# Kernel tuning notes

Measured on AMD Instinct MI355X. Metric: run time of the kernel, lower is better.

The kernel has to match this reference:

```python
"""Hybrid autoregressive decoder trunk with DEPTH interleaved layers.

Even layers use a short gated convolution mixer. Odd layers use a mixture of dilated sliding-window attentions. Every token-mixing sub-layer also carries 4 memory cross-attention heads. All head groups of a layer share one combined input projection and one output projection. Each layer is followed by a ConvFFN channel mixer. Every sub-layer is sandwich RMS-normalised, and the post-norm output is added to the residual.

Inputs:
  x          (BATCH, SEQ, D_MODEL) float32   residual stream
  mem        (BATCH, 256, D_MODEL) float32   fixed memory tokens
  positions  (BATCH, SEQ) int32              token positions for rotary
  plus learned parameters (see setup_inputs).
Output: (BATCH, SEQ, D_MODEL).
"""
import jax, jax.numpy as jnp
from jax import lax

D_MODEL = 4096
BATCH = 1
SEQ = 8192
DEPTH = 2

N_MIXERS = 2
HEAD_DIM = 128
N_GROUP_HEADS = D_MODEL // 256
GROUP_WIDTH = N_GROUP_HEADS * HEAD_DIM
DILATED_GROUPS = ((128, 1), (512, 4), (2048, 16))
BLOCK = 128
CONV_WIDTH = 3 * D_MODEL // 4
SHORT_CONV = 3
MEM_TOKENS = 256
MEM_HEADS = 4
MEM_HEAD_DIM = D_MODEL // 16
MEM_WIDTH = MEM_HEADS * MEM_HEAD_DIM
D_FF = 11008
ROPE_THETA = 10000.0
EPS = 1e-6
NEG_INF = -1e30


def rmsnorm(x, g):
    xf = x.astype(jnp.float32)
    y = xf * lax.rsqrt(jnp.mean(xf * xf, axis=-1, keepdims=True) + EPS)
    return (y * g.astype(jnp.float32)).astype(x.dtype)


def causal_dwconv3(u, w):
    up = jnp.pad(u, ((0, 0), (SHORT_CONV - 1, 0), (0, 0)))
    return w[0] * up[:, :-2] + w[1] * up[:, 1:-1] + w[2] * up[:, 2:]


def rope_tables(positions):
    half = HEAD_DIM // 2
    inv_freq = ROPE_THETA ** (-jnp.arange(half, dtype=jnp.float32) * 2.0 / HEAD_DIM)
    ang = positions.astype(jnp.float32)[..., None] * inv_freq
    return jnp.cos(ang)[:, :, None, None, :], jnp.sin(ang)[:, :, None, None, :]


def apply_rope(t, cos, sin):
    tf = t.astype(jnp.float32)
    t1, t2 = jnp.split(tf, 2, axis=-1)
    return jnp.concatenate([t1 * cos - t2 * sin, t2 * cos + t1 * sin], axis=-1).astype(t.dtype)


def memory_attend(q, mem_k, mem_v):
    B, S, _ = q.shape
    qh = q.reshape(B, S, MEM_HEADS, MEM_HEAD_DIM)
    s = jnp.einsum("bshe,bmhe->bhsm", qh, mem_k, preferred_element_type=jnp.float32) * (MEM_HEAD_DIM ** -0.5)
    p = jax.nn.softmax(s, axis=-1).astype(mem_v.dtype)
    o = jnp.einsum("bhsm,bmhe->bshe", p, mem_v)
    return o.reshape(B, S, MEM_WIDTH)


def dilated_window_attention(q, k, v, dilation, steps):
    """Causal dilated sliding window attention.

    Query t attends keys t, t-d, ..., t-steps*d. Keys are gathered by stride: the sequence is split into d residue classes t = m*d + r. Each class is a causal window of `steps` over m, swept in banded blocks (own block + previous block).

    q,k,v (B,S,H,Dh). Returns o (B,S,H,Dh) and log-sum-exp (B,S,H) in float32.
    """
    B, S, H, Dh = q.shape
    L = S // dilation
    nb = -(-L // BLOCK)
    Lp = nb * BLOCK

    def blocks(t):
        t = t.reshape(B, L, dilation, H, Dh)
        t = jnp.pad(t, ((0, 0), (0, Lp - L), (0, 0), (0, 0), (0, 0)))
        return t.reshape(B, nb, BLOCK, dilation, H, Dh)

    def with_prev(t):
        prev = jnp.pad(t, ((0, 0), (1, 0), (0, 0), (0, 0), (0, 0), (0, 0)))[:, :-1]
        return jnp.concatenate([prev, t], axis=2)

    qb = blocks(q)
    kw = with_prev(blocks(k))
    vw = with_prev(blocks(v))
    s = jnp.einsum("bnqrhe,bnkrhe->bnrhqk", qb, kw, preferred_element_type=jnp.float32) * (Dh ** -0.5)
    qi = jnp.arange(BLOCK)[:, None]
    ki = jnp.arange(2 * BLOCK)[None, :]
    back = BLOCK + qi - ki
    blk = jnp.arange(nb)[:, None, None]
    valid = (back >= 0) & (back <= steps) & ((blk > 0) | (ki >= BLOCK))
    s = jnp.where(valid[None, :, None, None], s, NEG_INF)
    m = jnp.max(s, axis=-1, keepdims=True)
    p = jnp.exp(s - m)
    den = jnp.sum(p, axis=-1, keepdims=True)
    o = jnp.einsum("bnrhqk,bnkrhe->bnqrhe", (p / den).astype(v.dtype), vw)
    lse = (m + jnp.log(den))[..., 0]
    o = o.reshape(B, Lp, dilation, H, Dh)[:, :L].reshape(B, S, H, Dh)
    lse = lse.transpose(0, 1, 4, 2, 3).reshape(B, Lp, dilation, H)[:, :L].reshape(B, S, H)
    return o, lse


def short_conv_mixer(xn, w_in, conv_w, w_out, mem_k, mem_v):
    h = xn @ w_in
    b_gate = h[..., :CONV_WIDTH]
    c_gate = h[..., CONV_WIDTH:2 * CONV_WIDTH]
    u = h[..., 2 * CONV_WIDTH:3 * CONV_WIDTH]
    q_mem = h[..., 3 * CONV_WIDTH:]
    y = b_gate * causal_dwconv3(c_gate * u, conv_w)
    y_mem = memory_attend(q_mem, mem_k, mem_v)
    return jnp.concatenate([y, y_mem], axis=-1) @ w_out


def dilated_attention_mixer(xn, w_in, w_out, cos, sin, mem_k, mem_v):
    B, S, _ = xn.shape
    n_self = len(DILATED_GROUPS) * 3 * GROUP_WIDTH
    h = xn @ w_in
    qkv = h[..., :n_self].reshape(B, S, len(DILATED_GROUPS), 3, N_GROUP_HEADS, HEAD_DIM)
    q = apply_rope(qkv[:, :, :, 0], cos, sin)
    k = apply_rope(qkv[:, :, :, 1], cos, sin)
    v = qkv[:, :, :, 2]
    outs, lses = [], []
    for g, (window, dilation) in enumerate(DILATED_GROUPS):
        o, lse = dilated_window_attention(q[:, :, g], k[:, :, g], v[:, :, g], dilation, window // dilation)
        outs.append(o)
        lses.append(lse)
    alpha = jax.nn.softmax(jnp.stack(lses, axis=0), axis=0)
    merged = jnp.sum(alpha[..., None] * jnp.stack(outs, axis=0).astype(jnp.float32), axis=0)
    merged = merged.astype(xn.dtype).reshape(B, S, GROUP_WIDTH)
    y_mem = memory_attend(h[..., n_self:], mem_k, mem_v)
    return jnp.concatenate([merged, y_mem], axis=-1) @ w_out


def conv_ffn(xn, w_gate, w_up, conv_w, w_down):
    g = causal_dwconv3(xn @ w_gate, conv_w)
    return (jax.nn.silu(g) * (xn @ w_up)) @ w_down


def setup_inputs(seed: int = 0) -> dict:
    key = jax.random.key(seed)
    ks = jax.random.split(key, 20)
    f32 = jnp.float32
    n_a = (DEPTH + 1) // 2
    n_b = DEPTH // 2

    def w(k, shape, fan_in):
        return jax.random.normal(k, shape, f32) * (fan_in ** -0.5)

    def gain(k, shape):
        return 1.0 + 0.02 * jax.random.normal(k, shape, f32)

    x = jax.random.normal(ks[0], (BATCH, SEQ, D_MODEL), f32)
    mem = jax.random.normal(ks[1], (BATCH, MEM_TOKENS, D_MODEL), f32)
    offset = jax.random.randint(ks[2], (BATCH, 1), 0, 4096, dtype=jnp.int32)
    positions = offset + jnp.arange(SEQ, dtype=jnp.int32)[None, :]
    n_attn_in = len(DILATED_GROUPS) * 3 * GROUP_WIDTH + MEM_WIDTH
    return {
        "x": x,
        "mem": mem,
        "positions": positions,
        "g_mem": gain(ks[3], (D_MODEL,)),
        "w_mem_kv": w(ks[4], (D_MODEL, 2 * MEM_WIDTH), D_MODEL),
        "g_mix_pre": gain(ks[5], (DEPTH, D_MODEL)),
        "g_mix_post": gain(ks[6], (DEPTH, D_MODEL)),
        "g_ffn_pre": gain(ks[7], (DEPTH, D_MODEL)),
        "g_ffn_post": gain(ks[8], (DEPTH, D_MODEL)),
        "w_conv_in": w(ks[9], (n_a, D_MODEL, 3 * CONV_WIDTH + MEM_WIDTH), D_MODEL),
        "conv_mix_w": w(ks[10], (n_a, SHORT_CONV, CONV_WIDTH), SHORT_CONV),
        "w_conv_out": w(ks[11], (n_a, CONV_WIDTH + MEM_WIDTH, D_MODEL), CONV_WIDTH + MEM_WIDTH),
        "w_attn_in": w(ks[12], (n_b, D_MODEL, n_attn_in), D_MODEL),
        "w_attn_out": w(ks[13], (n_b, GROUP_WIDTH + MEM_WIDTH, D_MODEL), GROUP_WIDTH + MEM_WIDTH),
        "w_ffn_gate": w(ks[14], (DEPTH, D_MODEL, D_FF), D_MODEL),
        "w_ffn_up": w(ks[15], (DEPTH, D_MODEL, D_FF), D_MODEL),
        "conv_ffn_w": w(ks[16], (DEPTH, SHORT_CONV, D_FF), SHORT_CONV),
        "w_ffn_down": w(ks[17], (DEPTH, D_FF, D_MODEL), D_FF),
    }


def reference(x, mem, positions, g_mem, w_mem_kv, g_mix_pre, g_mix_post, g_ffn_pre, g_ffn_post,
              w_conv_in, conv_mix_w, w_conv_out, w_attn_in, w_attn_out,
              w_ffn_gate, w_ffn_up, conv_ffn_w, w_ffn_down):
    B = x.shape[0]
    kv = (rmsnorm(mem, g_mem) @ w_mem_kv).reshape(B, mem.shape[1], 2, MEM_HEADS, MEM_HEAD_DIM)
    mem_k, mem_v = kv[:, :, 0], kv[:, :, 1]
    cos, sin = rope_tables(positions)
    for i in range(DEPTH):
        j = i // N_MIXERS
        xn = rmsnorm(x, g_mix_pre[i])
        if i % N_MIXERS == 0:
            y = short_conv_mixer(xn, w_conv_in[j], conv_mix_w[j], w_conv_out[j], mem_k, mem_v)
        else:
            y = dilated_attention_mixer(xn, w_attn_in[j], w_attn_out[j], cos, sin, mem_k, mem_v)
        x = x + rmsnorm(y, g_mix_post[i])
        xn = rmsnorm(x, g_ffn_pre[i])
        y = conv_ffn(xn, w_ffn_gate[i], w_ffn_up[i], conv_ffn_w[i], w_ffn_down[i])
        x = x + rmsnorm(y, g_ffn_post[i])
    return x
```

## Files before the change

kernel.hip:

```cpp
#include <hip/hip_runtime.h>
#include <cstdio>
#include <cstdint>

#define LAS __attribute__((address_space(3)))
#define GAS __attribute__((address_space(1)))
typedef unsigned short bf16_t;
typedef short bf16x8 __attribute__((ext_vector_type(8)));
typedef short s16x4 __attribute__((ext_vector_type(4)));
typedef float f32x4 __attribute__((ext_vector_type(4)));
typedef unsigned u32x4 __attribute__((ext_vector_type(4)));
typedef unsigned u32x2 __attribute__((ext_vector_type(2)));

constexpr int SEQ = 8192, DM = 4096, DFF = 11008, CW = 3072, MW = 1024, GW = 2048, NMEM = 256, NHEAD = 16, HDIM = 128;
constexpr int N_CI = 3 * CW + MW;
constexpr int N_AI = 9 * GW + MW;
constexpr int N_GU = 2 * DFF;
constexpr int K_CO = CW + MW;
constexpr int K_AO = GW + MW;
constexpr float EPS = 1e-6f;

#ifndef ONE_LAUNCH
#define ONE_LAUNCH 1
#endif
constexpr int NPHASE = 19;
#ifndef DEFER
#define DEFER 1
#endif
constexpr int D6_WD1_HI = DEFER ? 48 : 0;
constexpr int D15_WD1_HI = DEFER ? 96 : 0;
constexpr int D10_UP1_HI = 0;
constexpr int D10_GATE1 = DEFER ? 64 : 0;

constexpr size_t MiB = 1u << 20;
constexpr size_t WS_CTL = 0, CTL_ZERO_BYTES = 1 * MiB;
constexpr size_t WS_WKV = 1 * MiB;
constexpr size_t WS_WCI = WS_WKV + 16 * MiB;
constexpr size_t WS_WCO = WS_WCI + 80 * MiB;
constexpr size_t WS_WAI = WS_WCO + 32 * MiB;
constexpr size_t WS_WAO = WS_WAI + 152 * MiB;
constexpr size_t WS_WGU = WS_WAO + 24 * MiB;
constexpr size_t WS_WD  = WS_WGU + 2 * 172 * MiB;
constexpr size_t WS_XN  = WS_WD + 2 * 86 * MiB;
constexpr size_t WS_R   = WS_XN + 64 * MiB;
constexpr size_t WS_S   = WS_R + 344 * MiB;
constexpr size_t WS_MEMN = WS_S + 172 * MiB;
constexpr size_t WS_KV  = WS_MEMN + 2 * MiB;
constexpr size_t WS_COS = WS_KV + 1 * MiB;
constexpr size_t WS_SIN = WS_COS + 2 * MiB;
constexpr size_t WS_LSE = WS_SIN + 2 * MiB;
constexpr size_t WS_HALOG = WS_LSE + 2 * MiB;
constexpr size_t WS_FIRSTG = WS_HALOG + 3 * MiB;
constexpr size_t WS_FIRSTU = WS_FIRSTG + 3 * MiB;
constexpr size_t WS_XRES = WS_FIRSTU + 3 * MiB;
constexpr size_t WS_END = WS_XRES + 64 * MiB;
constexpr int CW_BAR = 4096;

constexpr int RING_BYTES = 131072;
constexpr int LDSCTL_OFF = 146432;
constexpr int LDS_BYTES = 147456;

__device__ __forceinline__ unsigned cvt_pk_bf16(float lo, float hi) { unsigned r; asm("v_cvt_pk_bf16_f32 %0, %1, %2" : "=v"(r) : "v"(lo), "v"(hi)); return r; }
__device__ __forceinline__ float bf_lo(unsigned w) { return __uint_as_float(w << 16); }
__device__ __forceinline__ float bf_hi(unsigned w) { return __uint_as_float(w & 0xffff0000u); }
__device__ __forceinline__ int fresh_lane() { int l; asm volatile("v_mbcnt_lo_u32_b32 %0, -1, 0\n\tv_mbcnt_hi_u32_b32 %0, -1, %0" : "=v"(l)); return l; }
__device__ __forceinline__ int fresh_tid() { int t = threadIdx.x; asm volatile("" : "+v"(t)); return t; }
__device__ __forceinline__ float wave_sum(float v) {
#pragma unroll
    for (int o = 1; o < 64; o <<= 1) v += __shfl_xor(v, o);
    return v;
}

__constant__ float INV_FREQ[64] = {
1.000000000e+00f, 8.659643531e-01f, 7.498942018e-01f, 6.493816376e-01f, 5.623413324e-01f, 4.869675338e-01f, 4.216965139e-01f, 3.651741147e-01f, 3.162277639e-01f, 2.738419771e-01f, 2.371373773e-01f, 2.053525001e-01f, 1.778279394e-01f, 1.539926529e-01f, 1.333521456e-01f, 1.154781953e-01f,
1.000000015e-01f, 8.659642935e-02f, 7.498942316e-02f, 6.493816525e-02f, 5.623413250e-02f, 4.869675264e-02f, 4.216964915e-02f, 3.651741147e-02f, 3.162277490e-02f, 2.738419548e-02f, 2.371373773e-02f, 2.053525113e-02f, 1.778279431e-02f, 1.539926510e-02f, 1.333521400e-02f, 1.154781971e-02f,
9.999999776e-03f, 8.659643121e-03f, 7.498942316e-03f, 6.493816152e-03f, 5.623413250e-03f, 4.869675264e-03f, 4.216964822e-03f, 3.651741194e-03f, 3.162277630e-03f, 2.738419687e-03f, 2.371373819e-03f, 2.053525066e-03f, 1.778279431e-03f, 1.539926510e-03f, 1.333521446e-03f, 1.154782018e-03f,
1.000000047e-03f, 8.659643354e-04f, 7.498941850e-04f, 6.493816036e-04f, 5.623413017e-04f, 4.869675322e-04f, 4.216965172e-04f, 3.651741135e-04f, 3.162277571e-04f, 2.738419571e-04f, 2.371373703e-04f, 2.053525095e-04f, 1.778279402e-04f, 1.539926598e-04f, 1.333521504e-04f, 1.154782003e-04f };

namespace pg8 {
constexpr int BM = 256, BK = 64, HALF = 128, HTB = HALF * BK * 2, STAGE_BYTES = 8 * HTB, NXCD = 8, WGM = 8;
__host__ __device__ __forceinline__ int lds_byte(int r, int c) { const int st = (r >> 4) * 2 + (c >> 5), rr = r & 15, cc = c & 31, ob = rr * 64 + cc * 2; return st * 1024 + (ob ^ (((ob >> 9) & 1) << 5)); }
__host__ __device__ __forceinline__ void stage_rc(int b, int& R, int& C) { const int st = b / 1024, sb = b % 1024, swz = sb ^ (((sb >> 9) & 1) << 5); R = (st >> 1) * 16 + swz / 64; C = (st & 1) * 32 + (swz % 64) / 2; }
__host__ __device__ __forceinline__ int perm32(int rho) { const int n = rho >> 4, i = rho & 15; return 8 * (i >> 2) + 4 * n + (i & 3); }

struct Unit { int pm, pn; };
struct SameTileOrder { int n;
    __device__ bool next(int i, Unit& u) const { if (i >= n) return false; u.pm = 0; u.pn = 0; return true; }
    __device__ __forceinline__ void a_ready(const Unit&) const {}
    __device__ __forceinline__ void done(const Unit&) const {} };
struct Gemm { const bf16_t* A; const bf16_t* Bt; int K, lda, ldb; };

struct StaticOrder {
    int nM, nN, nwg, G, c;
    __host__ __device__ void init(int M, int N, int G_, int c_) { nM = M / BM; nN = N / BM; nwg = nM * nN; G = G_; c = c_; }
    __host__ __device__ bool next(int i, Unit& u) const {
        const long L = (long)i * G + c; if (L >= nwg) return false;
        int wgid = (int)L; { const int q = nwg / NXCD, r = nwg % NXCD, xcd = wgid % NXCD, off = wgid / NXCD; wgid = (xcd < r ? xcd * (q + 1) : r * (q + 1) + (xcd - r) * q) + off; }
        const int nig = WGM * nN, gid = wgid / nig, fm = gid * WGM, gsz = (nM - fm) < WGM ? (nM - fm) : WGM;
        u.pm = fm + ((wgid % nig) % gsz); u.pn = (wgid % nig) / gsz; return true;
    }
    __device__ __forceinline__ void a_ready(const Unit&) const {}
    __device__ __forceinline__ void done(const Unit&) const {}
};

struct EpiStore {
    static constexpr bool PERM = true, AFTER_DRAIN = false;
    bf16_t* O; int ldc;
    __device__ __forceinline__ void operator()(const f32x4 (&acc)[2][2][4][2], const Unit& u, int wr, int wc, int fr, int fq) const {
        const int row0 = u.pm * BM + wr * 64 + fr, col0 = u.pn * BM + wc * 32 + 8 * fq;
#pragma unroll
        for (int ai = 0; ai < 2; ++ai)
#pragma unroll
            for (int m = 0; m < 4; ++m) { bf16_t* rowp = O + (size_t)(row0 + ai * HALF + m * 16) * ldc + col0;
#pragma unroll
                for (int bj = 0; bj < 2; ++bj) { const f32x4 v0 = acc[ai][bj][m][0], v1 = acc[ai][bj][m][1];
                    u32x4 w; w.x = cvt_pk_bf16(v0[0], v0[1]); w.y = cvt_pk_bf16(v0[2], v0[3]); w.z = cvt_pk_bf16(v1[0], v1[1]); w.w = cvt_pk_bf16(v1[2], v1[3]);
                    *(u32x4*)(rowp + bj * HALF) = w; } }
    }
};
struct EpiQKV {
    static constexpr bool PERM = true, AFTER_DRAIN = false;
    bf16_t* QKVL; bf16_t* QM; const float* cosT; const float* sinT;
    __device__ __forceinline__ void operator()(const f32x4 (&acc)[2][2][4][2], const Unit& u, int wr, int wc, int fr, int fq) const {
        const int colt = u.pn * BM;
        const int row0 = u.pm * BM + wr * 64 + fr;
        if (colt >= 9 * GW) {
            const int col0 = colt - 9 * GW + wc * 32 + 8 * fq;
#pragma unroll
            for (int ai = 0; ai < 2; ++ai)
#pragma unroll
                for (int m = 0; m < 4; ++m) { bf16_t* rowp = QM + (size_t)(row0 + ai * HALF + m * 16) * MW + col0;
#pragma unroll
                    for (int bj = 0; bj < 2; ++bj) { const f32x4 v0 = acc[ai][bj][m][0], v1 = acc[ai][bj][m][1];
                        u32x4 w; w.x = cvt_pk_bf16(v0[0], v0[1]); w.y = cvt_pk_bf16(v0[2], v0[3]); w.z = cvt_pk_bf16(v1[0], v1[1]); w.w = cvt_pk_bf16(v1[2], v1[3]);
                        *(u32x4*)(rowp + bj * HALF) = w; } }
        } else {
            const int g = colt / (3 * GW), rem = colt % (3 * GW), part = rem / GW, hd0 = (rem % GW) / HDIM, dsh = 2 * g, dm1 = (1 << dsh) - 1;
            bf16_t* slab0 = QKVL + (size_t)((g * 3 + part) * NHEAD + hd0) * SEQ * HDIM;
            if (part == 2) {
#pragma unroll
                for (int ai = 0; ai < 2; ++ai)
#pragma unroll
                    for (int m = 0; m < 4; ++m) { const int row = row0 + ai * HALF + m * 16; const int rp = ((row & dm1) << (13 - dsh)) + (row >> dsh);
#pragma unroll
                        for (int bj = 0; bj < 2; ++bj) { const f32x4 v0 = acc[ai][bj][m][0], v1 = acc[ai][bj][m][1];
                            u32x4 w; w.x = cvt_pk_bf16(v0[0], v0[1]); w.y = cvt_pk_bf16(v0[2], v0[3]); w.z = cvt_pk_bf16(v1[0], v1[1]); w.w = cvt_pk_bf16(v1[2], v1[3]);
                            *(u32x4*)(slab0 + ((size_t)bj * SEQ + rp) * HDIM + wc * 32 + 8 * fq) = w; } }
            } else {
                const int x0 = wc * 32 + 8 * fq, hh = x0 >> 6, d0 = x0 & 63;
#pragma unroll
                for (int ai = 0; ai < 2; ++ai)
#pragma unroll
                    for (int m = 0; m < 4; ++m) { const int row = row0 + ai * HALF + m * 16; const int rp = ((row & dm1) << (13 - dsh)) + (row >> dsh);
                        const f32x4 c0 = *(const f32x4*)(cosT + (size_t)row * 64 + d0), c1 = *(const f32x4*)(cosT + (size_t)row * 64 + d0 + 4);
                        const f32x4 s0 = *(const f32x4*)(sinT + (size_t)row * 64 + d0), s1 = *(const f32x4*)(sinT + (size_t)row * 64 + d0 + 4);
                        const f32x4 a0 = acc[ai][0][m][0], a1 = acc[ai][0][m][1], b0 = acc[ai][1][m][0], b1 = acc[ai][1][m][1];
                        const f32x4 o10 = a0 * c0 - b0 * s0, o11 = a1 * c1 - b1 * s1, o20 = b0 * c0 + a0 * s0, o21 = b1 * c1 + a1 * s1;
                        bf16_t* rowp = slab0 + ((size_t)hh * SEQ + rp) * HDIM + d0;
                        u32x4 w; w.x = cvt_pk_bf16(o10[0], o10[1]); w.y = cvt_pk_bf16(o10[2], o10[3]); w.z = cvt_pk_bf16(o11[0], o11[1]); w.w = cvt_pk_bf16(o11[2], o11[3]);
                        *(u32x4*)(rowp) = w;
                        w.x = cvt_pk_bf16(o20[0], o20[1]); w.y = cvt_pk_bf16(o20[2], o20[3]); w.z = cvt_pk_bf16(o21[0], o21[1]); w.w = cvt_pk_bf16(o21[2], o21[3]);
                        *(u32x4*)(rowp + 64) = w;
                        asm volatile("" ::: "memory"); }
            }
        }
    }
};
__device__ __forceinline__ float dpp_ror1(float v) { return __builtin_bit_cast(float, __builtin_amdgcn_update_dpp(0, __builtin_bit_cast(int, v), 0x121, 0xf, 0xf, false)); }
__device__ __forceinline__ float dpp_ror2(float v) { return __builtin_bit_cast(float, __builtin_amdgcn_update_dpp(0, __builtin_bit_cast(int, v), 0x122, 0xf, 0xf, false)); }
struct EpiFfn {
    static constexpr bool PERM = true, AFTER_DRAIN = false;
    bf16_t* ACT; const float* cw; float* HALOG; float* FIRSTG; float* FIRSTU; LAS unsigned char* xl;
    __device__ __forceinline__ void operator()(const f32x4 (&acc)[2][2][4][2], const Unit& u, int wr, int wc, int fr, int fq) const {
        const int ch0 = u.pn * 128 + wc * 32 + 8 * fq;
        LAS f32x4* hl = (LAS f32x4*)xl;
        if (fr >= 14) {
#pragma unroll
            for (int ai = 0; ai < 2; ++ai) { const int idx = ((((ai * 2 + wr) * 4 + wc) * 2 + (fr - 14)) * 4 + fq) * 2; hl[idx] = acc[ai][0][3][0]; hl[idx + 1] = acc[ai][0][3][1]; }
        }
        float w0[8], w1[8], w2[8];
        { const f32x4 a0 = *(const f32x4*)(cw + ch0), a1 = *(const f32x4*)(cw + ch0 + 4), b0 = *(const f32x4*)(cw + DFF + ch0), b1 = *(const f32x4*)(cw + DFF + ch0 + 4), c0 = *(const f32x4*)(cw + 2 * DFF + ch0), c1 = *(const f32x4*)(cw + 2 * DFF + ch0 + 4);
#pragma unroll
          for (int i = 0; i < 4; ++i) { w0[i] = a0[i]; w0[4 + i] = a1[i]; w1[i] = b0[i]; w1[4 + i] = b1[i]; w2[i] = c0[i]; w2[4 + i] = c1[i]; } }
        asm volatile("s_waitcnt lgkmcnt(0)" ::: "memory"); __builtin_amdgcn_s_barrier(); asm volatile("" ::: "memory");
#pragma unroll
        for (int ai = 0; ai < 2; ++ai) {
            const bool ext = (wr == 0 && ai == 0);
            float x14[8], x15[8];
            if (ext) {
#pragma unroll
                for (int i = 0; i < 8; ++i) { x14[i] = 0.f; x15[i] = 0.f; }
            } else {
                const int sai = (wr == 1) ? ai : 0, swr = (wr == 1) ? 0 : 1;
                const int b = ((((sai * 2 + swr) * 4 + wc) * 2) * 4 + fq) * 2;
                const f32x4 p0 = hl[b], p1 = hl[b + 1], q0 = hl[b + 8], q1 = hl[b + 9];
#pragma unroll
                for (int i = 0; i < 4; ++i) { x14[i] = p0[i]; x14[4 + i] = p1[i]; x15[i] = q0[i]; x15[4 + i] = q1[i]; }
            }
            float r1p[8], r2p[8];
#pragma unroll
            for (int i = 0; i < 8; ++i) { r1p[i] = x15[i]; r2p[i] = (fr == 0) ? x14[i] : x15[i]; }
#pragma unroll
            for (int m = 0; m < 4; ++m) {
                float cur[8], up[8], o[8];
#pragma unroll
                for (int i = 0; i < 4; ++i) { cur[i] = acc[ai][0][m][0][i]; cur[4 + i] = acc[ai][0][m][1][i]; up[i] = acc[ai][1][m][0][i]; up[4 + i] = acc[ai][1][m][1][i]; }
                const int row = u.pm * BM + ai * HALF + wr * 64 + m * 16 + fr;
#pragma unroll
                for (int i = 0; i < 8; ++i) {
                    const float r1 = dpp_ror1(cur[i]), r2 = dpp_ror2(cur[i]);
                    const float p1 = (fr >= 1) ? r1 : r1p[i], p2 = (fr >= 2) ? r2 : r2p[i];
                    const float g = w0[i] * p2 + w1[i] * p1 + w2[i] * cur[i];
                    o[i] = g * __builtin_amdgcn_rcpf(1.0f + __builtin_amdgcn_exp2f(-1.4426950408889634f * g)) * up[i];
                    r1p[i] = r1; r2p[i] = r2;
                }
                const bool first2 = ext && m == 0 && fr < 2 && u.pm > 0;
                if (!first2) {
                    u32x4 w; w.x = cvt_pk_bf16(o[0], o[1]); w.y = cvt_pk_bf16(o[2], o[3]); w.z = cvt_pk_bf16(o[4], o[5]); w.w = cvt_pk_bf16(o[6], o[7]);
                    *(u32x4*)(ACT + (size_t)row * DFF + ch0) = w;
                } else {
                    float* fg = FIRSTG + (size_t)(u.pm * 2 + fr) * DFF + ch0; float* fu = FIRSTU + (size_t)(u.pm * 2 + fr) * DFF + ch0;
                    *(f32x4*)fg = acc[ai][0][m][0]; *(f32x4*)(fg + 4) = acc[ai][0][m][1]; *(f32x4*)fu = acc[ai][1][m][0]; *(f32x4*)(fu + 4) = acc[ai][1][m][1];
                }
                if (ai == 1 && wr == 1 && m == 3 && fr >= 14) { float* hg = HALOG + (size_t)(u.pm * 2 + fr - 14) * DFF + ch0; *(f32x4*)hg = acc[ai][0][m][0]; *(f32x4*)(hg + 4) = acc[ai][0][m][1]; }
            }
        }
    }
};

template <class Epi, class Sched, bool ALIGN_EPI>
__device__ __forceinline__ void gemm_phase(LAS unsigned char* lds, const Gemm g, const Sched& S, const Epi& E) {
    const int tid = fresh_tid(), wid = __builtin_amdgcn_readfirstlane(tid >> 6), lane = tid & 63, wr = wid >> 2, wc = wid & 3, fr = lane & 15, fq = lane >> 4;
    const int K = g.K, nt = K / BK;
    unsigned voffA[2], voffB[2];
#pragma unroll
    for (int i = 0; i < 2; ++i) { int R, C; stage_rc(tid * 16 + i * 8192, R, C); const int Rb = Epi::PERM ? ((R & ~31) + perm32(R & 31)) : R;
        voffA[i] = (unsigned)(R * g.lda + C) * 2u; voffB[i] = (unsigned)(Rb * g.ldb + C) * 2u; }
    const size_t kstep = (size_t)(BK * 2);
    const size_t hstepA = (size_t)HALF * g.lda * 2, hstepB = (size_t)HALF * g.ldb * 2;
    const size_t tstepA = 2 * hstepA, tstepB = 2 * hstepB;
    const unsigned ldsw = (unsigned)wid * 1024u;
    const int aoff = lds_byte(wr * 64 + fr, fq * 8), boff = lds_byte(wc * 32 + fr, fq * 8);
#define PG8_SA(b, h) (((b) * 2 + (h)) * HTB)
#define PG8_SB(b, h) ((4 + (b) * 2 + (h)) * HTB)
#define PG8_STAGE(bufoff, gbase, voff) do { _Pragma("unroll") for (int _i = 0; _i < 2; ++_i) \
        __builtin_amdgcn_global_load_lds((const unsigned*)((const char*)(gbase) + (voff)[_i]), (LAS unsigned*)(lds + (bufoff) + ldsw + _i * 8192), 16, 0, 0); } while (0)
#define PG8_LDA(dst, b, h) do { _Pragma("unroll") for (int m = 0; m < 4; ++m) _Pragma("unroll") for (int k = 0; k < 2; ++k) dst[m][k] = *(const LAS bf16x8*)(lds + PG8_SA(b, h) + aoff + m * 2048 + k * 1024); } while (0)
#define PG8_LDB(dst, b, h) do { _Pragma("unroll") for (int n = 0; n < 2; ++n) _Pragma("unroll") for (int k = 0; k < 2; ++k) dst[n][k] = *(const LAS bf16x8*)(lds + PG8_SB(b, h) + boff + n * 2048 + k * 1024); } while (0)
#define PG8_MMA(ai, bj, At, Bt) do { __builtin_amdgcn_s_setprio(1); _Pragma("unroll") for (int m = 0; m < 4; ++m) _Pragma("unroll") for (int n = 0; n < 2; ++n) _Pragma("unroll") for (int k = 0; k < 2; ++k) \
        acc[ai][bj][m][n] = __builtin_amdgcn_mfma_f32_16x16x32_bf16(Bt[n][k], At[m][k], acc[ai][bj][m][n], 0, 0, 0); __builtin_amdgcn_s_setprio(0); } while (0)
#define PG8_WAIT_V(n) asm volatile("s_waitcnt vmcnt(" #n ")" ::: "memory")
#define PG8_WAIT_L(n) asm volatile("s_waitcnt lgkmcnt(" #n ")" ::: "memory")
#define PG8_BAR __builtin_amdgcn_s_barrier()
#define PG8_SCHED __builtin_amdgcn_sched_barrier(0)
    Unit cur, nxt; int ui = 0;
    if (!S.next(0, cur)) return;
    f32x4 acc[2][2][4][2];
#pragma unroll
    for (int a = 0; a < 2; ++a)
#pragma unroll
        for (int b = 0; b < 2; ++b)
#pragma unroll
            for (int m = 0; m < 4; ++m)
#pragma unroll
                for (int n = 0; n < 2; ++n) acc[a][b][m][n] = (f32x4){0.f, 0.f, 0.f, 0.f};
    bf16x8 At[4][2], B0[2][2], B1[2][2];
    const char* cA = (const char*)g.A + (size_t)cur.pm * tstepA; const char* cB = (const char*)g.Bt + (size_t)cur.pn * tstepB;
    S.a_ready(cur);
    PG8_STAGE(PG8_SB(0, 0), cB, voffB); PG8_STAGE(PG8_SB(0, 1), cB + hstepB, voffB); PG8_STAGE(PG8_SA(0, 0), cA, voffA); PG8_STAGE(PG8_SA(0, 1), cA + hstepA, voffA);
    if (wr == 1) PG8_BAR;
    PG8_WAIT_V(2); PG8_BAR;
    PG8_STAGE(PG8_SB(1, 0), cB + kstep, voffB); PG8_STAGE(PG8_SA(1, 0), cA + kstep, voffA); PG8_STAGE(PG8_SB(1, 1), cB + hstepB + kstep, voffB);
    PG8_WAIT_V(6); PG8_BAR;
    for (;;) {
        const bool has_next = S.next(ui + 1, nxt);
        const char* nA = has_next ? (const char*)g.A + (size_t)nxt.pm * tstepA : cA; const char* nB = has_next ? (const char*)g.Bt + (size_t)nxt.pn * tstepB : cB;
        for (int t = 0; t < nt; t += 2) {
            const bool last = (t == nt - 2);
            const char* a1 = cA + (size_t)(t + 1) * kstep;
            const char* a2 = last ? nA : cA + (size_t)(t + 2) * kstep; const char* b2 = last ? nB : cB + (size_t)(t + 2) * kstep;
            const char* a3 = a2 + kstep; const char* b3 = b2 + kstep;
            if (last && has_next) S.a_ready(nxt);
            PG8_LDB(B0, 0, 0); PG8_LDB(B1, 0, 1); PG8_SCHED; PG8_LDA(At, 0, 0); PG8_STAGE(PG8_SA(1, 1), a1 + hstepA, voffA);
            PG8_WAIT_V(8); PG8_WAIT_L(0); PG8_BAR; PG8_MMA(0, 0, At, B0); PG8_MMA(0, 1, At, B1); PG8_BAR; PG8_SCHED;
            PG8_LDA(At, 0, 1); PG8_STAGE(PG8_SB(0, 0), b2, voffB); PG8_STAGE(PG8_SB(0, 1), b2 + hstepB, voffB); PG8_STAGE(PG8_SA(0, 0), a2, voffA);
            PG8_WAIT_V(8); PG8_WAIT_L(0); PG8_BAR; PG8_MMA(1, 0, At, B0); PG8_MMA(1, 1, At, B1); PG8_BAR; PG8_SCHED;
            PG8_LDB(B0, 1, 0); PG8_LDB(B1, 1, 1); PG8_SCHED; PG8_LDA(At, 1, 0); PG8_STAGE(PG8_SA(0, 1), a2 + hstepA, voffA);
            PG8_WAIT_V(8); PG8_WAIT_L(0); PG8_BAR; PG8_MMA(0, 0, At, B0); PG8_MMA(0, 1, At, B1); PG8_BAR; PG8_SCHED;
            PG8_LDA(At, 1, 1); PG8_STAGE(PG8_SB(1, 0), b3, voffB); PG8_STAGE(PG8_SB(1, 1), b3 + hstepB, voffB); PG8_STAGE(PG8_SA(1, 0), a3, voffA);
            PG8_WAIT_V(8); PG8_WAIT_L(0); PG8_BAR; PG8_MMA(1, 0, At, B0); PG8_MMA(1, 1, At, B1); PG8_BAR; PG8_SCHED;
        }
        if constexpr (ALIGN_EPI) { if (wr == 0) PG8_BAR; }
        E(acc, cur, wr, wc, fr, fq); S.done(cur);
        if (!has_next) break;
#pragma unroll
        for (int a = 0; a < 2; ++a)
#pragma unroll
            for (int b = 0; b < 2; ++b)
#pragma unroll
                for (int m = 0; m < 4; ++m)
#pragma unroll
                    for (int n = 0; n < 2; ++n) acc[a][b][m][n] = (f32x4){0.f, 0.f, 0.f, 0.f};
        cur = nxt; cA = nA; cB = nB; ++ui;
        if constexpr (ALIGN_EPI) { if (wr == 1) PG8_BAR; }
    }
    PG8_WAIT_V(0);
    if constexpr (!ALIGN_EPI) { if (wr == 0) PG8_BAR; }
    PG8_BAR;
#undef PG8_SA
#undef PG8_SB
#undef PG8_STAGE
#undef PG8_LDA
#undef PG8_LDB
#undef PG8_MMA
#undef PG8_WAIT_V
#undef PG8_WAIT_L
#undef PG8_BAR
#undef PG8_SCHED
}
}

#define XB_TMO      128
#define XB_XCNT(j)  (256  + 64 * (j))
#define XB_XSUB(j)  (1280 + 64 * (j))
#define XB_XGEN(j)  (2304 + 64 * (j))
#define XB_TOP      3328
#define XB_TOPGEN   3392
#define XCD_BAR_WORDS 3456
#define XB_SPIN_CAP (1u << 18)
__device__ __forceinline__ unsigned xb_ld(unsigned* p)              { return __hip_atomic_load(p, __ATOMIC_RELAXED, __HIP_MEMORY_SCOPE_AGENT); }
__device__ __forceinline__ unsigned xb_add(unsigned* p, unsigned v) { return __hip_atomic_fetch_add(p, v, __ATOMIC_RELAXED, __HIP_MEMORY_SCOPE_AGENT); }
__device__ __forceinline__ unsigned xb_xcc_id() { return (unsigned)__builtin_amdgcn_s_getreg((3 << 11) | 20) & 0xFu; }
#define XB_SPIN(cond, bar) do { unsigned _sp = 0; while (cond) { __builtin_amdgcn_s_sleep(1); \
    if ((++_sp & 255u) == 0u) { if (xb_ld(&(bar)[XB_TMO])) break; if (_sp > XB_SPIN_CAP) { atomicAdd(&(bar)[XB_TMO], 1u); break; } } } } while (0)
struct XcdBarrier { unsigned* bar; unsigned x; volatile LAS unsigned* st; };
__device__ __forceinline__ XcdBarrier xcd_barrier_post(unsigned* bar, volatile LAS unsigned* st) {
    XcdBarrier b; b.bar = bar; b.x = xb_xcc_id(); b.st = st;
    if (threadIdx.x == 0) (void)xb_add(&bar[XB_XCNT(b.x)], 1u);
    return b;
}
__device__ __forceinline__ void xcd_barrier_complete(unsigned* bar, unsigned x, unsigned& nloc, unsigned& nx) {
    const unsigned G = gridDim.x * gridDim.y * gridDim.z;
    unsigned sum, cnt, mine, sp = 0u;
    for (;;) {
        sum = 0u; cnt = 0u; mine = 0u;
#pragma unroll
        for (unsigned j = 0; j < 16; ++j) { const unsigned c = xb_ld(&bar[XB_XCNT(j)]); sum += c; cnt += (c > 0u) ? 1u : 0u; mine = (j == x) ? c : mine; }
        if (sum == G) break;
        __builtin_amdgcn_s_sleep(1);
        if ((++sp & 255u) == 0u) { if (xb_ld(&bar[XB_TMO])) break; if (sp > XB_SPIN_CAP) { atomicAdd(&bar[XB_TMO], 1u); break; } }
    }
    nloc = mine > 0u ? mine : 1u; nx = cnt > 0u ? cnt : 1u;
}
__device__ __forceinline__ void xcd_barrier(const XcdBarrier& b) {
    asm volatile("s_waitcnt vmcnt(0)" ::: "memory");
    __syncthreads();
    if (threadIdx.x == 0) {
        unsigned* bar = b.bar;
        __builtin_amdgcn_s_waitcnt(0);
        unsigned nloc = b.st[0], nx = b.st[1];
        if (nloc == 0u) { xcd_barrier_complete(bar, b.x, nloc, nx); b.st[0] = nloc; b.st[1] = nx; }
        const unsigned old = xb_add(&bar[XB_XSUB(b.x)], 1u);
        const unsigned gen = old / nloc;
        if (old + 1u == (gen + 1u) * nloc) {
            __builtin_amdgcn_fence(__ATOMIC_RELEASE, "agent");
            asm volatile("s_waitcnt vmcnt(0)" ::: "memory");
            const unsigned og = xb_add(&bar[XB_TOP], 1u);
            const unsigned tg = og / nx;
            if (og + 1u == (tg + 1u) * nx) xb_add(&bar[XB_TOPGEN], 1u);
            else XB_SPIN(xb_ld(&bar[XB_TOPGEN]) == tg, bar);
            __builtin_amdgcn_fence(__ATOMIC_ACQUIRE, "agent");
            xb_add(&bar[XB_XGEN(b.x)], 1u);
            asm volatile("s_waitcnt vmcnt(0)" ::: "memory");
        } else {
            XB_SPIN(xb_ld(&bar[XB_XGEN(b.x)]) == gen, bar);
            __builtin_amdgcn_fence(__ATOMIC_ACQUIRE, "agent");
            asm volatile("s_waitcnt vmcnt(0)" ::: "memory");
        }
    }
    __syncthreads();
}

template <int MODE  >
__device__ __forceinline__ void cvt_matrix(const float* W, int K, int N, bf16_t* WT, int row_off, LAS float* scr, int gw, int ngw, int, int kb_lo = 0, int kb_hi = -1) {
    const int lane = fresh_lane();
    if (kb_hi < 0) kb_hi = K / 64;
    const int nblk = N / 32, nitems = (kb_hi - kb_lo) * nblk;
    for (int item = gw; item < nitems; item += ngw) {
        const int kb = kb_lo + item / nblk, nb = item % nblk, k0 = 64 * kb, n0 = 32 * nb;
#pragma unroll 8
        for (int i = 0; i < 32; ++i) { const int kk = 2 * i + (lane >> 5); scr[kk * 33 + (lane & 31)] = W[(size_t)(k0 + kk) * N + n0 + (lane & 31)]; }
        asm volatile("s_waitcnt lgkmcnt(0)" ::: "memory");
        int d0 = n0;
        if (MODE == 1) { if (n0 < 9 * GW && (n0 % (3 * GW)) < 2 * GW) d0 = (n0 & ~0xC0) | ((n0 & 0x40) << 1) | ((n0 & 0x80) >> 1); }
        if (MODE == 2) d0 = (n0 >> 7) * 256 + (n0 & 127);
        if (MODE == 3) d0 = (n0 >> 7) * 256 + 128 + (n0 & 127);
        const int c = lane & 7;
#pragma unroll
        for (int j = 0; j < 4; ++j) { const int n = (lane >> 3) + 8 * j; const LAS float* s = scr + (8 * c) * 33 + n;
            u32x4 o; o.x = cvt_pk_bf16(s[0 * 33], s[1 * 33]); o.y = cvt_pk_bf16(s[2 * 33], s[3 * 33]); o.z = cvt_pk_bf16(s[4 * 33], s[5 * 33]); o.w = cvt_pk_bf16(s[6 * 33], s[7 * 33]);
            *(u32x4*)(WT + (size_t)(row_off + d0 + n) * K + k0 + 8 * c) = o; }
        asm volatile("s_waitcnt lgkmcnt(0)" ::: "memory");
    }
}
template <int MODE>
__device__ __forceinline__ void cvt_matrix2(const float* W, int K, int N, bf16_t* WT, LAS unsigned char* scr, int gw, int ngw, int kb_lo, int kb_hi) {
    constexpr int P = 144;
    const int lane = fresh_lane(), l16 = lane & 15, g4 = lane >> 4, q = l16 >> 2, p = l16 & 3;
    const int nblk = N / 64, nitems = (kb_hi - kb_lo) * nblk;
    const unsigned tra = (unsigned)(size_t)scr + (unsigned)((8 * g4 + q) * P + p * 8);
    if (gw >= nitems) return;
    f32x4 vn[16];
    { const int kb = kb_lo + gw / nblk, nb = gw % nblk; const float* src = W + (size_t)(64 * kb + g4) * N + 64 * nb + l16 * 4;
#pragma unroll
      for (int i = 0; i < 16; ++i) vn[i] = *(const f32x4*)(src + (size_t)(4 * i) * N); }
    for (int item = gw; item < nitems; item += ngw) {
        const int kb = kb_lo + item / nblk, nb = item % nblk, k0 = 64 * kb, n0 = 64 * nb;
        f32x4 v[16];
#pragma unroll
        for (int i = 0; i < 16; ++i) v[i] = vn[i];
        if (item + ngw < nitems) {
            const int it2 = item + ngw, kb2 = kb_lo + it2 / nblk, nb2 = it2 % nblk; const float* src = W + (size_t)(64 * kb2 + g4) * N + 64 * nb2 + l16 * 4;
#pragma unroll
            for (int i = 0; i < 16; ++i) vn[i] = *(const f32x4*)(src + (size_t)(4 * i) * N);
        }
#pragma unroll
        for (int i = 0; i < 16; ++i) { u32x2 w; w.x = cvt_pk_bf16(v[i].x, v[i].y); w.y = cvt_pk_bf16(v[i].z, v[i].w); *(LAS u32x2*)(scr + (4 * i + g4) * P + l16 * 8) = w; }
        asm volatile("s_waitcnt lgkmcnt(0)" ::: "memory");
        int d0 = n0;
        if (MODE == 1) { if (n0 < 9 * GW && (n0 % (3 * GW)) < 2 * GW) d0 = (n0 & ~0xC0) | ((n0 & 0x40) << 1) | ((n0 & 0x80) >> 1); }
        if (MODE == 2) d0 = (n0 >> 7) * 256 + (n0 & 127);
        if (MODE == 3) d0 = (n0 >> 7) * 256 + 128 + (n0 & 127);
        bf16_t* dst = WT + (size_t)(d0 + l16) * K + k0 + 8 * g4;
#define TRRD(dst_, off) asm volatile("ds_read_b64_tr_b16 %0, %1 offset:%2" : "=&v"(dst_) : "v"(tra), "i"(off) : "memory")
#define CVT_OUT(nbk, h) do { s16x4 lo_, hi_; TRRD(lo_, (32 * (h)) * P + (nbk) * 32); TRRD(hi_, (32 * (h) + 4) * P + (nbk) * 32); asm volatile("s_waitcnt lgkmcnt(0)" ::: "memory"); \
        *(bf16x8*)(dst + (size_t)(16 * (nbk)) * K + 32 * (h)) = (bf16x8){lo_[0], lo_[1], lo_[2], lo_[3], hi_[0], hi_[1], hi_[2], hi_[3]}; } while (0)
        CVT_OUT(0, 0); CVT_OUT(0, 1); CVT_OUT(1, 0); CVT_OUT(1, 1); CVT_OUT(2, 0); CVT_OUT(2, 1); CVT_OUT(3, 0); CVT_OUT(3, 1);
#undef CVT_OUT
#undef TRRD
        asm volatile("s_waitcnt lgkmcnt(0)" ::: "memory");
    }
}
__device__ __forceinline__ void rms_row_to_bf16(const float* xrow, const float* g, bf16_t* orow, int) {
    const int lane = fresh_lane();
    const f32x4* xr = (const f32x4*)xrow + lane;
    f32x4 v[16]; float s = 0.f;
#pragma unroll
    for (int j = 0; j < 16; ++j) { v[j] = xr[64 * j]; s += (v[j].x * v[j].x + v[j].y * v[j].y) + (v[j].z * v[j].z + v[j].w * v[j].w); }
    const float rstd = 1.0f / sqrtf(wave_sum(s) * (1.f / DM) + EPS);
    const f32x4* gr = (const f32x4*)g + lane; u32x2* o8 = (u32x2*)orow + lane;
#pragma unroll
    for (int j = 0; j < 16; ++j) { const f32x4 gv = gr[64 * j]; u32x2 w; w.x = cvt_pk_bf16(v[j].x * rstd * gv.x, v[j].y * rstd * gv.y); w.y = cvt_pk_bf16(v[j].z * rstd * gv.z, v[j].w * rstd * gv.w); o8[64 * j] = w; }
}
template <bool SRC_F32, bool DST_F32, bool HAS_XN>
__device__ __forceinline__ void norm_res_row(const void* xsrc, const bf16_t* yrow, const float* gpost, const float* gpre, void* xout, bf16_t* xn) {
    const int lane = fresh_lane();
    const u32x2* yr = (const u32x2*)yrow + lane; f32x4 y[16]; float s = 0.f;
#pragma unroll
    for (int j = 0; j < 16; ++j) { const u32x2 w = yr[64 * j]; y[j] = (f32x4){bf_lo(w.x), bf_hi(w.x), bf_lo(w.y), bf_hi(w.y)}; s += (y[j].x * y[j].x + y[j].y * y[j].y) + (y[j].z * y[j].z + y[j].w * y[j].w); }
    const float rstd = 1.0f / sqrtf(wave_sum(s) * (1.f / DM) + EPS);
    const f32x4* gp = (const f32x4*)gpost + lane; float s2 = 0.f;
#pragma unroll
    for (int j = 0; j < 16; ++j) { f32x4 xv;
        if (SRC_F32) xv = ((const f32x4*)xsrc + lane)[64 * j]; else { const u32x2 w = ((const u32x2*)xsrc + lane)[64 * j]; xv = (f32x4){bf_lo(w.x), bf_hi(w.x), bf_lo(w.y), bf_hi(w.y)}; }
        const f32x4 gv = gp[64 * j]; y[j] = xv + y[j] * rstd * gv;
        if (DST_F32) ((f32x4*)xout + lane)[64 * j] = y[j];
        else { u32x2 w; w.x = cvt_pk_bf16(y[j].x, y[j].y); w.y = cvt_pk_bf16(y[j].z, y[j].w); ((u32x2*)xout + lane)[64 * j] = w; y[j] = (f32x4){bf_lo(w.x), bf_hi(w.x), bf_lo(w.y), bf_hi(w.y)}; }
        s2 += (y[j].x * y[j].x + y[j].y * y[j].y) + (y[j].z * y[j].z + y[j].w * y[j].w); }
    if (HAS_XN) {
        const float rstd2 = 1.0f / sqrtf(wave_sum(s2) * (1.f / DM) + EPS);
        const f32x4* gr = (const f32x4*)gpre + lane; u32x2* o8 = (u32x2*)xn + lane;
#pragma unroll
        for (int j = 0; j < 16; ++j) { const f32x4 gv = gr[64 * j]; u32x2 w; w.x = cvt_pk_bf16(y[j].x * rstd2 * gv.x, y[j].y * rstd2 * gv.y); w.y = cvt_pk_bf16(y[j].z * rstd2 * gv.z, y[j].w * rstd2 * gv.w); o8[64 * j] = w; }
    }
}
__device__ __forceinline__ void unpack8(const u32x4 w, float (&f)[8]) { f[0] = bf_lo(w.x); f[1] = bf_hi(w.x); f[2] = bf_lo(w.y); f[3] = bf_hi(w.y); f[4] = bf_lo(w.z); f[5] = bf_hi(w.z); f[6] = bf_lo(w.w); f[7] = bf_hi(w.w); }
__device__ __forceinline__ u32x4 pack8f(const float (&f)[8]) { u32x4 w; w.x = cvt_pk_bf16(f[0], f[1]); w.y = cvt_pk_bf16(f[2], f[3]); w.z = cvt_pk_bf16(f[4], f[5]); w.w = cvt_pk_bf16(f[6], f[7]); return w; }

__device__ __forceinline__ void conv_gate_phase(const bf16_t* H, const float* cw  , bf16_t* A2  , int gtid, int nthreads) {
    constexpr int RB = 32, NCG = CW / 8, NIT = (SEQ / RB) * NCG;
    asm volatile("" : "+v"(gtid));
    for (int it = gtid; it < NIT; it += nthreads) {
        const int cg = it % NCG, rb = it / NCG, c0 = cg * 8, t0 = rb * RB;
        float w0[8], w1[8], w2[8], m2[8], m1[8];
#pragma unroll
        for (int i = 0; i < 8; ++i) { w0[i] = cw[c0 + i]; w1[i] = cw[CW + c0 + i]; w2[i] = cw[2 * CW + c0 + i]; m2[i] = 0.f; m1[i] = 0.f; }
        if (t0 >= 2) {
            float a[8], b[8];
            unpack8(*(const u32x4*)(H + (size_t)(t0 - 2) * N_CI + CW + c0), a); unpack8(*(const u32x4*)(H + (size_t)(t0 - 2) * N_CI + 2 * CW + c0), b);
#pragma unroll
            for (int i = 0; i < 8; ++i) m2[i] = a[i] * b[i];
            unpack8(*(const u32x4*)(H + (size_t)(t0 - 1) * N_CI + CW + c0), a); unpack8(*(const u32x4*)(H + (size_t)(t0 - 1) * N_CI + 2 * CW + c0), b);
#pragma unroll
            for (int i = 0; i < 8; ++i) m1[i] = a[i] * b[i];
        }
#pragma unroll 4
        for (int r = 0; r < RB; ++r) {
            const bf16_t* hr = H + (size_t)(t0 + r) * N_CI + c0;
            float bg[8], cgt[8], uu[8], o[8];
            unpack8(*(const u32x4*)(hr), bg); unpack8(*(const u32x4*)(hr + CW), cgt); unpack8(*(const u32x4*)(hr + 2 * CW), uu);
#pragma unroll
            for (int i = 0; i < 8; ++i) { const float cu = cgt[i] * uu[i]; o[i] = bg[i] * (w0[i] * m2[i] + w1[i] * m1[i] + w2[i] * cu); m2[i] = m1[i]; m1[i] = cu; }
            *(u32x4*)(A2 + (size_t)(t0 + r) * K_CO + c0) = pack8f(o);
        }
    }
}
__device__ __forceinline__ void ffn_fix_phase(const float* HALOG, const float* FIRSTG, const float* FIRSTU, const float* cw, bf16_t* ACT, int gtid, int nthreads) {
    constexpr int NC4 = DFF / 4, NIT = 31 * NC4;
    asm volatile("" : "+v"(gtid));
    for (int it = gtid; it < NIT; it += nthreads) {
        const int pm = 1 + it / NC4, c = (it % NC4) * 4;
        const f32x4 gm2 = *(const f32x4*)(HALOG + (size_t)((pm - 1) * 2 + 0) * DFF + c), gm1 = *(const f32x4*)(HALOG + (size_t)((pm - 1) * 2 + 1) * DFF + c);
        const f32x4 g0 = *(const f32x4*)(FIRSTG + (size_t)(pm * 2 + 0) * DFF + c), g1 = *(const f32x4*)(FIRSTG + (size_t)(pm * 2 + 1) * DFF + c);
        const f32x4 u0 = *(const f32x4*)(FIRSTU + (size_t)(pm * 2 + 0) * DFF + c), u1 = *(const f32x4*)(FIRSTU + (size_t)(pm * 2 + 1) * DFF + c);
        const f32x4 w0 = *(const f32x4*)(cw + c), w1 = *(const f32x4*)(cw + DFF + c), w2 = *(const f32x4*)(cw + 2 * DFF + c);
        float o0[4], o1[4];
#pragma unroll
        for (int i = 0; i < 4; ++i) { const float a = w0[i] * gm2[i] + w1[i] * gm1[i] + w2[i] * g0[i], b = w0[i] * gm1[i] + w1[i] * g0[i] + w2[i] * g1[i];
            o0[i] = a / (1.0f + __expf(-a)) * u0[i]; o1[i] = b / (1.0f + __expf(-b)) * u1[i]; }
        u32x2 w; w.x = cvt_pk_bf16(o0[0], o0[1]); w.y = cvt_pk_bf16(o0[2], o0[3]); *(u32x2*)(ACT + (size_t)(256 * pm) * DFF + c) = w;
        w.x = cvt_pk_bf16(o1[0], o1[1]); w.y = cvt_pk_bf16(o1[2], o1[3]); *(u32x2*)(ACT + (size_t)(256 * pm + 1) * DFF + c) = w;
    }
}
__device__ __forceinline__ void merge_phase(const bf16_t* OG  , const float* LSE  , bf16_t* A2  , int gtid, int nthreads) {
    constexpr int NIT = SEQ * (GW / 8);
    asm volatile("" : "+v"(gtid));
    for (int it = gtid; it < NIT; it += nthreads) {
        const int ch = it % (GW / 8), t = it / (GW / 8), hd = ch >> 4, d8 = (ch & 15) * 8;
        const int r0 = t, r1 = (t & 3) * (SEQ / 4) + (t >> 2), r2 = (t & 15) * (SEQ / 16) + (t >> 4);
        const float l0 = LSE[(size_t)(0 * 16 + hd) * SEQ + r0], l1 = LSE[(size_t)(1 * 16 + hd) * SEQ + r1], l2 = LSE[(size_t)(2 * 16 + hd) * SEQ + r2];
        const float mx = fmaxf(l0, fmaxf(l1, l2));
        const float e0 = __expf(l0 - mx), e1 = __expf(l1 - mx), e2 = __expf(l2 - mx), inv = 1.0f / (e0 + e1 + e2);
        float a[8], b[8], c[8], o[8];
        unpack8(*(const u32x4*)(OG + ((size_t)(0 * 16 + hd) * SEQ + r0) * HDIM + d8), a); unpack8(*(const u32x4*)(OG + ((size_t)(1 * 16 + hd) * SEQ + r1) * HDIM + d8), b); unpack8(*(const u32x4*)(OG + ((size_t)(2 * 16 + hd) * SEQ + r2) * HDIM + d8), c);
#pragma unroll
        for (int i = 0; i < 8; ++i) o[i] = (e0 * a[i] + e1 * b[i] + e2 * c[i]) * inv;
        *(u32x4*)(A2 + (size_t)t * K_AO + ch * 8) = pack8f(o);
    }
}

template <int HD, int STR>
__device__ __forceinline__ void attn_load_tile(LAS unsigned char* dst, const bf16_t* src, long stride, int valid_from, int tid) {
    constexpr int CPR = HD / 8, PER = 256 * CPR / 512;
    u32x4 v[PER];
#pragma unroll
    for (int j = 0; j < PER; ++j) { const int idx = tid + 512 * j, row = idx / CPR, ch = idx % CPR;
        v[j] = (u32x4){0u, 0u, 0u, 0u}; if (row >= valid_from) v[j] = *(const u32x4*)(src + (long)row * stride + ch * 8); }
#pragma unroll
    for (int j = 0; j < PER; ++j) { const int idx = tid + 512 * j, row = idx / CPR, ch = idx % CPR; *(LAS u32x4*)(dst + row * STR + ch * 16) = v[j]; }
}
template <int HD, int NT, bool DIL>
__device__ __forceinline__ void attn_unit(LAS unsigned char* lds, const bf16_t* Qp, long qstride, const bf16_t* Kp, const bf16_t* Vp, long kvstride, int valid_from,
                                          bf16_t* Op, long ostride, float* lsep, float scale) {
    constexpr int KSTR = HD * 2 + 16, VSTR = HD * 2 + 32, NC = (NT + 1) / 2, NDT = HD / 16, NQC = HD / 32;
    constexpr bool BOTH = (256 * KSTR + 256 * VSTR) <= LDSCTL_OFF;
    const int tid = fresh_tid(), w = __builtin_amdgcn_readfirstlane(tid >> 6), lane = tid & 63, lq = lane & 15, g4 = lane >> 4;
    LAS unsigned char* Kl = lds; LAS unsigned char* Vl = BOTH ? lds + 256 * KSTR : lds;
    __syncthreads();
    attn_load_tile<HD, KSTR>(Kl, Kp, kvstride, valid_from, tid);
    if (BOTH) attn_load_tile<HD, VSTR>(Vl, Vp, kvstride, valid_from, tid);
    bf16x8 qf[NQC];
#pragma unroll
    for (int c = 0; c < NQC; ++c) qf[c] = *(const bf16x8*)(Qp + (long)(16 * w + lq) * qstride + 32 * c + 8 * g4);
    __syncthreads();
    const int jt0 = DIL ? w : 0;
    f32x4 s[NT];
#pragma unroll
    for (int j = 0; j < NT; ++j) { s[j] = (f32x4){0.f, 0.f, 0.f, 0.f}; const LAS unsigned char* kr = Kl + (16 * (jt0 + j) + lq) * KSTR + 16 * g4;
#pragma unroll
        for (int c = 0; c < NQC; ++c) { const bf16x8 kf = *(const LAS bf16x8*)(kr + 64 * c); s[j] = __builtin_amdgcn_mfma_f32_16x16x32_bf16(kf, qf[c], s[j], 0, 0, 0); } }
    if (!BOTH) { __syncthreads(); attn_load_tile<HD, VSTR>(Vl, Vp, kvstride, valid_from, tid); }
    const float NEG = -__builtin_inff();
    float mx = NEG;
    const int qi = 16 * w + lq;
#pragma unroll
    for (int j = 0; j < NT; ++j)
#pragma unroll
        for (int e = 0; e < 4; ++e) { if (DIL) { const int kr = 16 * (jt0 + j) + 4 * g4 + e; const bool ok = (kr >= qi) && (kr <= qi + 128) && (kr >= valid_from); s[j][e] = ok ? s[j][e] : NEG; } mx = fmaxf(mx, s[j][e]); }
    mx = fmaxf(mx, __shfl_xor(mx, 16)); mx = fmaxf(mx, __shfl_xor(mx, 32));
    const float c2 = scale * 1.4426950408889634f, mb = -mx * c2; float sum = 0.f;
#pragma unroll
    for (int j = 0; j < NT; ++j)
#pragma unroll
        for (int e = 0; e < 4; ++e) { const float p = __builtin_amdgcn_exp2f(fmaf(s[j][e], c2, mb)); s[j][e] = p; sum += p; }
    sum += __shfl_xor(sum, 16); sum += __shfl_xor(sum, 32);
    const float inv = 1.0f / sum;
    bf16x8 pf[NC];
#pragma unroll
    for (int cc = 0; cc < NC; ++cc) { u32x4 wv; wv.x = cvt_pk_bf16(s[2 * cc][0], s[2 * cc][1]); wv.y = cvt_pk_bf16(s[2 * cc][2], s[2 * cc][3]);
        if (2 * cc + 1 < NT) { wv.z = cvt_pk_bf16(s[(2 * cc + 1) % NT][0], s[(2 * cc + 1) % NT][1]); wv.w = cvt_pk_bf16(s[(2 * cc + 1) % NT][2], s[(2 * cc + 1) % NT][3]); } else { wv.z = 0u; wv.w = 0u; }
        pf[cc] = __builtin_bit_cast(bf16x8, wv); }
    if (!BOTH) __syncthreads();
    f32x4 o[NDT];
#pragma unroll
    for (int dt = 0; dt < NDT; ++dt) o[dt] = (f32x4){0.f, 0.f, 0.f, 0.f};
    const unsigned vbase = (unsigned)(size_t)Vl + (unsigned)((16 * jt0 + 4 * g4 + (lq >> 2)) * VSTR + (lq & 3) * 8);
#pragma unroll
    for (int cc = 0; cc < NC; ++cc) {
        const unsigned va = vbase + (unsigned)(cc * 32 * VSTR);
        constexpr int T1OFF = 16 * VSTR;
        const bool has1 = (2 * cc + 1 < NT);
#pragma unroll
        for (int d4 = 0; d4 < NDT; d4 += 4) {
            s16x4 a0, a1, a2, a3, b0, b1, b2, b3;
#define TRRD(dst, addr, off) asm volatile("ds_read_b64_tr_b16 %0, %1 offset:%2" : "=&v"(dst) : "v"(addr), "i"(off) : "memory")
            if (has1) {
                TRRD(a0, va, (d4 + 0) * 32); TRRD(b0, va, (d4 + 0) * 32 + T1OFF); TRRD(a1, va, (d4 + 1) * 32); TRRD(b1, va, (d4 + 1) * 32 + T1OFF);
                TRRD(a2, va, (d4 + 2) * 32); TRRD(b2, va, (d4 + 2) * 32 + T1OFF); TRRD(a3, va, (d4 + 3) * 32); TRRD(b3, va, (d4 + 3) * 32 + T1OFF);
            } else {
                TRRD(a0, va, (d4 + 0) * 32); TRRD(b0, va, (d4 + 0) * 32); TRRD(a1, va, (d4 + 1) * 32); TRRD(b1, va, (d4 + 1) * 32);
                TRRD(a2, va, (d4 + 2) * 32); TRRD(b2, va, (d4 + 2) * 32); TRRD(a3, va, (d4 + 3) * 32); TRRD(b3, va, (d4 + 3) * 32);
            }
#undef TRRD
            asm volatile("s_waitcnt lgkmcnt(0)" ::: "memory"); __builtin_amdgcn_sched_barrier(0);
            o[d4 + 0] = __builtin_amdgcn_mfma_f32_16x16x32_bf16((bf16x8){a0[0], a0[1], a0[2], a0[3], b0[0], b0[1], b0[2], b0[3]}, pf[cc], o[d4 + 0], 0, 0, 0);
            o[d4 + 1] = __builtin_amdgcn_mfma_f32_16x16x32_bf16((bf16x8){a1[0], a1[1], a1[2], a1[3], b1[0], b1[1], b1[2], b1[3]}, pf[cc], o[d4 + 1], 0, 0, 0);
            o[d4 + 2] = __builtin_amdgcn_mfma_f32_16x16x32_bf16((bf16x8){a2[0], a2[1], a2[2], a2[3], b2[0], b2[1], b2[2], b2[3]}, pf[cc], o[d4 + 2], 0, 0, 0);
            o[d4 + 3] = __builtin_amdgcn_mfma_f32_16x16x32_bf16((bf16x8){a3[0], a3[1], a3[2], a3[3], b3[0], b3[1], b3[2], b3[3]}, pf[cc], o[d4 + 3], 0, 0, 0);
        }
    }
    bf16_t* orow = Op + (long)qi * ostride + 4 * g4;
#pragma unroll
    for (int dt = 0; dt < NDT; ++dt) { u32x2 wv; wv.x = cvt_pk_bf16(o[dt][0] * inv, o[dt][1] * inv); wv.y = cvt_pk_bf16(o[dt][2] * inv, o[dt][3] * inv); *(u32x2*)(orow + 16 * dt) = wv; }
    if (lsep && g4 == 0) lsep[qi] = mx * scale + __logf(sum);
}


__device__ __forceinline__ void attn_dil_unit(LAS unsigned char* lds, const bf16_t* Qs, const bf16_t* Ks, const bf16_t* Vs, int valid_from, bf16_t* Os, float* lsep, float scale) {
    constexpr int NT = 9, NC = 5, NDT = 8;
    const int tid = fresh_tid(), w = __builtin_amdgcn_readfirstlane(tid >> 6), lane = tid & 63, lq = lane & 15, g4 = lane >> 4;
    LAS unsigned char* Kl = lds; LAS unsigned char* Vl = lds + 65536;
    __syncthreads();
#pragma unroll
    for (int i = 0; i < 8; ++i) { const int row = 32 * w + 4 * i + g4;
        __builtin_amdgcn_global_load_lds((const unsigned*)(Ks + (size_t)row * HDIM + ((lq ^ (row & 15)) << 3)), (LAS unsigned*)(Kl + (w * 8 + i) * 1024), 16, 0, 0);
        __builtin_amdgcn_global_load_lds((const unsigned*)(Vs + (size_t)row * HDIM + ((lq ^ ((row & 7) << 1)) << 3)), (LAS unsigned*)(Vl + (w * 8 + i) * 1024), 16, 0, 0); }
    bf16x8 qf[4];
#pragma unroll
    for (int c = 0; c < 4; ++c) qf[c] = *(const bf16x8*)(Qs + (size_t)(16 * w + lq) * HDIM + 32 * c + 8 * g4);
    asm volatile("s_waitcnt vmcnt(0)" ::: "memory");
    __syncthreads();
    f32x4 s[NT];
    { unsigned ko[4];
#pragma unroll
      for (int c = 0; c < 4; ++c) ko[c] = (unsigned)(((4 * c + g4) ^ lq) << 4);
      const LAS unsigned char* kb = Kl + (16 * w + lq) * 256;
#pragma unroll
      for (int j = 0; j < NT; ++j) { s[j] = (f32x4){0.f, 0.f, 0.f, 0.f};
#pragma unroll
        for (int c = 0; c < 4; ++c) { const bf16x8 kf = *(const LAS bf16x8*)(kb + j * 4096 + ko[c]); s[j] = __builtin_amdgcn_mfma_f32_16x16x32_bf16(kf, qf[c], s[j], 0, 0, 0); } } }
    const float NEG = -__builtin_inff();
    float mx = NEG;
    const int qi = 16 * w + lq;
#pragma unroll
    for (int j = 0; j < NT; ++j)
#pragma unroll
        for (int e = 0; e < 4; ++e) { const int kr = 16 * (w + j) + 4 * g4 + e; const bool ok = (kr >= qi) && (kr <= qi + 128) && (kr >= valid_from); s[j][e] = ok ? s[j][e] : NEG; mx = fmaxf(mx, s[j][e]); }
    mx = fmaxf(mx, __shfl_xor(mx, 16)); mx = fmaxf(mx, __shfl_xor(mx, 32));
    const float c2 = scale * 1.4426950408889634f, mb = -mx * c2; float sum = 0.f;
#pragma unroll
    for (int j = 0; j < NT; ++j)
#pragma unroll
        for (int e = 0; e < 4; ++e) { const float p = __builtin_amdgcn_exp2f(fmaf(s[j][e], c2, mb)); s[j][e] = p; sum += p; }
    sum += __shfl_xor(sum, 16); sum += __shfl_xor(sum, 32);
    const float inv = 1.0f / sum;
    bf16x8 pf[NC];
#pragma unroll
    for (int cc = 0; cc < NC; ++cc) { u32x4 wv; wv.x = cvt_pk_bf16(s[2 * cc][0], s[2 * cc][1]); wv.y = cvt_pk_bf16(s[2 * cc][2], s[2 * cc][3]);
        if (2 * cc + 1 < NT) { wv.z = cvt_pk_bf16(s[(2 * cc + 1) % NT][0], s[(2 * cc + 1) % NT][1]); wv.w = cvt_pk_bf16(s[(2 * cc + 1) % NT][2], s[(2 * cc + 1) % NT][3]); } else { wv.z = 0u; wv.w = 0u; }
        pf[cc] = __builtin_bit_cast(bf16x8, wv); }
    f32x4 o[NDT];
#pragma unroll
    for (int dt = 0; dt < NDT; ++dt) o[dt] = (f32x4){0.f, 0.f, 0.f, 0.f};
    const int q4 = lq >> 2, p4 = lq & 3, kx = ((4 * g4 + q4) & 7) << 5;
    const unsigned vb = (unsigned)(size_t)Vl + (unsigned)((16 * w + 4 * g4 + q4) * 256 + ((p4 >> 1) << 4) + ((p4 & 1) << 3));
    unsigned va[NDT];
#pragma unroll
    for (int dt = 0; dt < NDT; ++dt) va[dt] = vb + (unsigned)((dt << 5) ^ kx);
#define TRRD(dst, addr, off) asm volatile("ds_read_b64_tr_b16 %0, %1 offset:%2" : "=&v"(dst) : "v"(addr), "i"(off) : "memory")
#pragma unroll
    for (int cc = 0; cc < NC; ++cc) {
        const int o0 = cc * 32 * 256, o1 = (2 * cc + 1 < NT) ? o0 + 16 * 256 : o0;
#pragma unroll
        for (int d4 = 0; d4 < NDT; d4 += 4) {
            s16x4 a0, a1, a2, a3, b0, b1, b2, b3;
            if (cc == 0) { TRRD(a0, va[d4 + 0], 0 * 8192); TRRD(b0, va[d4 + 0], 0 * 8192 + 4096); TRRD(a1, va[d4 + 1], 0 * 8192); TRRD(b1, va[d4 + 1], 0 * 8192 + 4096); TRRD(a2, va[d4 + 2], 0 * 8192); TRRD(b2, va[d4 + 2], 0 * 8192 + 4096); TRRD(a3, va[d4 + 3], 0 * 8192); TRRD(b3, va[d4 + 3], 0 * 8192 + 4096); }
            if (cc == 1) { TRRD(a0, va[d4 + 0], 1 * 8192); TRRD(b0, va[d4 + 0], 1 * 8192 + 4096); TRRD(a1, va[d4 + 1], 1 * 8192); TRRD(b1, va[d4 + 1], 1 * 8192 + 4096); TRRD(a2, va[d4 + 2], 1 * 8192); TRRD(b2, va[d4 + 2], 1 * 8192 + 4096); TRRD(a3, va[d4 + 3], 1 * 8192); TRRD(b3, va[d4 + 3], 1 * 8192 + 4096); }
            if (cc == 2) { TRRD(a0, va[d4 + 0], 2 * 8192); TRRD(b0, va[d4 + 0], 2 * 8192 + 4096); TRRD(a1, va[d4 + 1], 2 * 8192); TRRD(b1, va[d4 + 1], 2 * 8192 + 4096); TRRD(a2, va[d4 + 2], 2 * 8192); TRRD(b2, va[d4 + 2], 2 * 8192 + 4096); TRRD(a3, va[d4 + 3], 2 * 8192); TRRD(b3, va[d4 + 3], 2 * 8192 + 4096); }
            if (cc == 3) { TRRD(a0, va[d4 + 0], 3 * 8192); TRRD(b0, va[d4 + 0], 3 * 8192 + 4096); TRRD(a1, va[d4 + 1], 3 * 8192); TRRD(b1, va[d4 + 1], 3 * 8192 + 4096); TRRD(a2, va[d4 + 2], 3 * 8192); TRRD(b2, va[d4 + 2], 3 * 8192 + 4096); TRRD(a3, va[d4 + 3], 3 * 8192); TRRD(b3, va[d4 + 3], 3 * 8192 + 4096); }
            if (cc == 4) { TRRD(a0, va[d4 + 0], 4 * 8192); TRRD(b0, va[d4 + 0], 4 * 8192); TRRD(a1, va[d4 + 1], 4 * 8192); TRRD(b1, va[d4 + 1], 4 * 8192); TRRD(a2, va[d4 + 2], 4 * 8192); TRRD(b2, va[d4 + 2], 4 * 8192); TRRD(a3, va[d4 + 3], 4 * 8192); TRRD(b3, va[d4 + 3], 4 * 8192); }
            (void)o0; (void)o1;
            asm volatile("s_waitcnt lgkmcnt(0)" ::: "memory"); __builtin_amdgcn_sched_barrier(0);
            o[d4 + 0] = __builtin_amdgcn_mfma_f32_16x16x32_bf16((bf16x8){a0[0], a0[1], a0[2], a0[3], b0[0], b0[1], b0[2], b0[3]}, pf[cc], o[d4 + 0], 0, 0, 0);
            o[d4 + 1] = __builtin_amdgcn_mfma_f32_16x16x32_bf16((bf16x8){a1[0], a1[1], a1[2], a1[3], b1[0], b1[1], b1[2], b1[3]}, pf[cc], o[d4 + 1], 0, 0, 0);
            o[d4 + 2] = __builtin_amdgcn_mfma_f32_16x16x32_bf16((bf16x8){a2[0], a2[1], a2[2], a2[3], b2[0], b2[1], b2[2], b2[3]}, pf[cc], o[d4 + 2], 0, 0, 0);
            o[d4 + 3] = __builtin_amdgcn_mfma_f32_16x16x32_bf16((bf16x8){a3[0], a3[1], a3[2], a3[3], b3[0], b3[1], b3[2], b3[3]}, pf[cc], o[d4 + 3], 0, 0, 0);
        }
    }
#undef TRRD
    bf16_t* orow = Os + (size_t)qi * HDIM + 4 * g4;
#pragma unroll
    for (int dt = 0; dt < NDT; ++dt) { u32x2 wv; wv.x = cvt_pk_bf16(o[dt][0] * inv, o[dt][1] * inv); wv.y = cvt_pk_bf16(o[dt][2] * inv, o[dt][3] * inv); *(u32x2*)(orow + 16 * dt) = wv; }
    if (g4 == 0) lsep[qi] = mx * scale + __logf(sum);
}

struct Args {
    const float* x; const float* mem; const int* pos; const float* g_mem; const float* w_mem_kv; const float* g_mix_pre; const float* g_mix_post; const float* g_ffn_pre; const float* g_ffn_post;
    const float* w_conv_in; const float* conv_mix_w; const float* w_conv_out; const float* w_attn_in; const float* w_attn_out; const float* w_ffn_gate; const float* w_ffn_up; const float* conv_ffn_w; const float* w_ffn_down;
    float* out; unsigned char* ws; int ph_lo, ph_hi;
};

__global__ void __launch_bounds__(512, 2) fwd_kernel(Args a) {
    extern __shared__ __attribute__((aligned(16))) unsigned char lds_raw[];
    LAS unsigned char* lds = (LAS unsigned char*)lds_raw;
    volatile LAS unsigned* MISC = (volatile LAS unsigned*)(lds + LDSCTL_OFF);
    const int tid = threadIdx.x, lane = tid & 63, wave = __builtin_amdgcn_readfirstlane(tid >> 6);
    const int G = gridDim.x, bx = blockIdx.x;
    const int gtid = bx * 512 + tid, nthreads = G * 512, gw = bx * 8 + wave, ngw = G * 8;
    unsigned char* ws = a.ws;
    unsigned* ctl = (unsigned*)(ws + WS_CTL);
    bf16_t* WKV = (bf16_t*)(ws + WS_WKV); bf16_t* WCI = (bf16_t*)(ws + WS_WCI); bf16_t* WCO = (bf16_t*)(ws + WS_WCO); bf16_t* WAI = (bf16_t*)(ws + WS_WAI); bf16_t* WAO = (bf16_t*)(ws + WS_WAO);
    bf16_t* WGU = (bf16_t*)(ws + WS_WGU); bf16_t* WD = (bf16_t*)(ws + WS_WD);
    bf16_t* XN = (bf16_t*)(ws + WS_XN); bf16_t* H = (bf16_t*)(ws + WS_R); bf16_t* GU = (bf16_t*)(ws + WS_R); bf16_t* Y = (bf16_t*)(ws + WS_R);
    bf16_t* QKVL = (bf16_t*)(ws + WS_R); bf16_t* QM = (bf16_t*)(ws + WS_R + 288 * MiB);
    bf16_t* ACT = (bf16_t*)(ws + WS_S); bf16_t* A2 = (bf16_t*)(ws + WS_S); bf16_t* OG = (bf16_t*)(ws + WS_S + 64 * MiB);
    bf16_t* MEMN = (bf16_t*)(ws + WS_MEMN); bf16_t* KV = (bf16_t*)(ws + WS_KV); float* COS = (float*)(ws + WS_COS); float* SIN = (float*)(ws + WS_SIN); float* LSE = (float*)(ws + WS_LSE);
    bf16_t* XRES = (bf16_t*)(ws + WS_XRES);
    float* HALOG = (float*)(ws + WS_HALOG); float* FIRSTG = (float*)(ws + WS_FIRSTG); float* FIRSTU = (float*)(ws + WS_FIRSTU);

    for (int u = tid; u < (LDS_BYTES - LDSCTL_OFF) / 4; u += 512) ((LAS unsigned*)(lds + LDSCTL_OFF))[u] = 0u;
    __syncthreads();
    XcdBarrier bar; bar.bar = ctl + CW_BAR; bar.x = 0; bar.st = nullptr;
    if (ONE_LAUNCH) bar = xcd_barrier_post(ctl + CW_BAR, MISC + 8);
    const int lo = a.ph_lo, hi = a.ph_hi;
#define IN(k) (lo <= (k) && (k) < hi)
#define SEAM(k) do { if (IN(k) && IN((k) + 1)) xcd_barrier(bar); } while (0)
    constexpr size_t SZ_GU = (size_t)N_GU * DM, SZ_D = (size_t)DM * DFF;

    if (IN(0)) {
        LAS float* scr = (LAS float*)(lds + wave * 16384);
        cvt_matrix<0>(a.w_mem_kv, DM, 2 * MW, WKV, 0, scr, gw, ngw, lane);
        for (int m = gw; m < NMEM; m += ngw) rms_row_to_bf16(a.mem + (size_t)m * DM, a.g_mem, MEMN + (size_t)m * DM, lane);
        for (int m = gw; m < SEQ; m += ngw) rms_row_to_bf16(a.x + (size_t)m * DM, a.g_mix_pre, XN + (size_t)m * DM, lane);
        for (int idx = gtid; idx < SEQ * 64; idx += nthreads) { const int t = idx >> 6, i = idx & 63;
            const float ang = (float)a.pos[t] * INV_FREQ[i];
            const double kq = rint((double)ang * 0.15915494309189535); double r = fma(-kq, 6.283185307179586, (double)ang); r = fma(-kq, 2.4492935982947064e-16, r);
            const float rf = (float)r; COS[idx] = cosf(rf); SIN[idx] = sinf(rf); }
    }
    SEAM(0);
    if (IN(1)) {
        if (bx < 8) {
            pg8::Gemm g{MEMN, WKV, DM, DM, DM}; pg8::StaticOrder S; S.init(NMEM, 2 * MW, 8, bx);
            pg8::EpiStore E{KV, 2 * MW};
            pg8::gemm_phase<pg8::EpiStore, pg8::StaticOrder, true>(lds, g, S, E);
        } else {
            LAS float* scr = (LAS float*)(lds + wave * 16384);
            const int cw_ = (bx - 8) * 8 + wave, ncw = (G - 8) * 8;
            cvt_matrix<0>(a.w_conv_in, DM, N_CI, WCI, 0, scr, cw_, ncw, lane);
            cvt_matrix<0>(a.w_conv_out, K_CO, DM, WCO, 0, scr, cw_, ncw, lane);
            cvt_matrix<2>(a.w_ffn_gate, DM, DFF, WGU, 0, scr, cw_, ncw, lane);
            cvt_matrix<3>(a.w_ffn_up, DM, DFF, WGU, 0, scr, cw_, ncw, lane);
            cvt_matrix<0>(a.w_ffn_down, DFF, DM, WD, 0, scr, cw_, ncw, lane);
            cvt_matrix<1>(a.w_attn_in, DM, N_AI, WAI, 0, scr, cw_, ncw, lane);
            cvt_matrix<0>(a.w_attn_out, K_AO, DM, WAO, 0, scr, cw_, ncw, lane);
            cvt_matrix<2>(a.w_ffn_gate + SZ_D, DM, DFF, WGU + SZ_GU, 0, scr, cw_, ncw, lane, D10_GATE1, 64);
            cvt_matrix<3>(a.w_ffn_up + SZ_D, DM, DFF, WGU + SZ_GU, 0, scr, cw_, ncw, lane, D10_UP1_HI, 64);
            cvt_matrix<0>(a.w_ffn_down + SZ_D, DFF, DM, WD + SZ_D, 0, scr, cw_, ncw, lane, D15_WD1_HI, 172);
        }
    }
    SEAM(1);
    if (IN(2)) {
        pg8::Gemm g{XN, WCI, DM, DM, DM}; pg8::StaticOrder S; S.init(SEQ, N_CI, G, bx);
        pg8::EpiStore E{H, N_CI};
        pg8::gemm_phase<pg8::EpiStore, pg8::StaticOrder, true>(lds, g, S, E);
    }
    SEAM(2);
    if (IN(3)) {
        for (int u = bx; u < 4 * (SEQ / 128); u += G) { const int hd = u / (SEQ / 128), qb = u % (SEQ / 128);
            attn_unit<256, 16, false>(lds, H + (size_t)(128 * qb) * N_CI + 3 * CW + 256 * hd, N_CI, KV + 256 * hd, KV + MW + 256 * hd, 2 * MW, 0,
                                      A2 + (size_t)(128 * qb) * K_CO + CW + 256 * hd, K_CO, nullptr, 0.0625f); }
        conv_gate_phase(H, a.conv_mix_w, A2, gtid, nthreads);
    }
    SEAM(3);
    if (IN(4)) {
        pg8::Gemm g{A2, WCO, K_CO, K_CO, K_CO}; pg8::StaticOrder S; S.init(SEQ, DM, G, bx);
        pg8::EpiStore E{Y, DM};
        pg8::gemm_phase<pg8::EpiStore, pg8::StaticOrder, true>(lds, g, S, E);
    }
    SEAM(4);
    if (IN(5)) { for (int m = gw; m < SEQ; m += ngw) norm_res_row<true, false, true>(a.x + (size_t)m * DM, Y + (size_t)m * DM, a.g_mix_post, a.g_ffn_pre, XRES + (size_t)m * DM, XN + (size_t)m * DM); }
    SEAM(5);
    if (IN(6)) {
        pg8::Gemm g{XN, WGU, DM, DM, DM}; pg8::StaticOrder S; S.init(SEQ, N_GU, G, bx);
        pg8::EpiFfn E{ACT, a.conv_ffn_w, HALOG, FIRSTG, FIRSTU, lds + RING_BYTES};
        pg8::gemm_phase<pg8::EpiFfn, pg8::StaticOrder, true>(lds, g, S, E);
        if (DEFER && bx >= 192) cvt_matrix2<0>(a.w_ffn_down + SZ_D, DFF, DM, WD + SZ_D, lds + wave * 9216, (bx - 192) * 8 + wave, (G - 192) * 8, 0, D6_WD1_HI);
    }
    SEAM(6);
    if (IN(7)) ffn_fix_phase(HALOG, FIRSTG, FIRSTU, a.conv_ffn_w, ACT, gtid, nthreads);
    SEAM(7);
    if (IN(8)) {
        pg8::Gemm g{ACT, WD, DFF, DFF, DFF}; pg8::StaticOrder S; S.init(SEQ, DM, G, bx);
        pg8::EpiStore E{Y, DM};
        pg8::gemm_phase<pg8::EpiStore, pg8::StaticOrder, true>(lds, g, S, E);
    }
    SEAM(8);
    if (IN(9)) { for (int m = gw; m < SEQ; m += ngw) norm_res_row<false, false, true>(XRES + (size_t)m * DM, Y + (size_t)m * DM, a.g_ffn_post, a.g_mix_pre + DM, XRES + (size_t)m * DM, XN + (size_t)m * DM); }
    SEAM(9);
    if (IN(10)) {
        pg8::Gemm g{XN, WAI, DM, DM, DM}; pg8::StaticOrder S; S.init(SEQ, N_AI, G, bx);
        pg8::EpiQKV E{QKVL, QM, COS, SIN};
        pg8::gemm_phase<pg8::EpiQKV, pg8::StaticOrder, true>(lds, g, S, E);
        if (DEFER && bx >= 128) { cvt_matrix2<2>(a.w_ffn_gate + SZ_D, DM, DFF, WGU + SZ_GU, lds + wave * 9216, (bx - 128) * 8 + wave, (G - 128) * 8, 0, D10_GATE1);
                                  cvt_matrix2<3>(a.w_ffn_up + SZ_D, DM, DFF, WGU + SZ_GU, lds + wave * 9216, (bx - 128) * 8 + wave, (G - 128) * 8, 0, D10_UP1_HI); }
    }
    SEAM(10);
    if (IN(11)) {
        const int per = (3 * 16 * 64 + G - 1) / G;
        for (int k = 0; k < per; ++k) {
            const int u = bx * per + k; if (u >= 3 * 16 * 64) break;
            const int grp = u >> 10, rem = u & 1023, hd = rem >> 6, blk = rem & 63;
            const int dsh = 2 * grp, nbr = 64 >> dsh, r = blk / nbr, nb = blk % nbr;
            const size_t rowq = (size_t)r * (SEQ >> dsh) + 128 * nb;
            const bf16_t* qs = QKVL + ((size_t)((grp * 3 + 0) * NHEAD + hd) * SEQ + rowq) * HDIM;
            const bf16_t* ks = QKVL + ((size_t)((grp * 3 + 1) * NHEAD + hd) * SEQ + rowq) * HDIM - 128 * HDIM;
            const bf16_t* vs = QKVL + ((size_t)((grp * 3 + 2) * NHEAD + hd) * SEQ + rowq) * HDIM - 128 * HDIM;
            attn_dil_unit(lds, qs, ks, vs, nb == 0 ? 128 : 0, OG + ((size_t)(grp * NHEAD + hd) * SEQ + rowq) * HDIM, LSE + (size_t)(grp * NHEAD + hd) * SEQ + rowq, 0.08838834764831845f);
        }
        for (int u = bx; u < 4 * (SEQ / 128); u += G) { const int hd = u / (SEQ / 128), qb = u % (SEQ / 128);
            attn_unit<256, 16, false>(lds, QM + (size_t)(128 * qb) * MW + 256 * hd, MW, KV + 256 * hd, KV + MW + 256 * hd, 2 * MW, 0,
                                      A2 + (size_t)(128 * qb) * K_AO + GW + 256 * hd, K_AO, nullptr, 0.0625f); }
    }
    SEAM(11);
    if (IN(12)) merge_phase(OG, LSE, A2, gtid, nthreads);
    SEAM(12);
    if (IN(13)) {
        pg8::Gemm g{A2, WAO, K_AO, K_AO, K_AO}; pg8::StaticOrder S; S.init(SEQ, DM, G, bx);
        pg8::EpiStore E{Y, DM};
        pg8::gemm_phase<pg8::EpiStore, pg8::StaticOrder, true>(lds, g, S, E);
    }
    SEAM(13);
    if (IN(14)) { for (int m = gw; m < SEQ; m += ngw) norm_res_row<false, false, true>(XRES + (size_t)m * DM, Y + (size_t)m * DM, a.g_mix_post + DM, a.g_ffn_pre + DM, XRES + (size_t)m * DM, XN + (size_t)m * DM); }
    SEAM(14);
    if (IN(15)) {
        pg8::Gemm g{XN, WGU + SZ_GU, DM, DM, DM}; pg8::StaticOrder S; S.init(SEQ, N_GU, G, bx);
        pg8::EpiFfn E{ACT, a.conv_ffn_w + 3 * DFF, HALOG, FIRSTG, FIRSTU, lds + RING_BYTES};
        pg8::gemm_phase<pg8::EpiFfn, pg8::StaticOrder, true>(lds, g, S, E);
        if (DEFER && bx >= 192) cvt_matrix2<0>(a.w_ffn_down + SZ_D, DFF, DM, WD + SZ_D, lds + wave * 9216, (bx - 192) * 8 + wave, (G - 192) * 8, D6_WD1_HI, D15_WD1_HI);
    }
    SEAM(15);
    if (IN(16)) ffn_fix_phase(HALOG, FIRSTG, FIRSTU, a.conv_ffn_w + 3 * DFF, ACT, gtid, nthreads);
    SEAM(16);
    if (IN(17)) {
        pg8::Gemm g{ACT, WD + SZ_D, DFF, DFF, DFF}; pg8::StaticOrder S; S.init(SEQ, DM, G, bx);
        pg8::EpiStore E{Y, DM};
        pg8::gemm_phase<pg8::EpiStore, pg8::StaticOrder, true>(lds, g, S, E);
    }
    SEAM(17);
    if (IN(18)) { for (int m = gw; m < SEQ; m += ngw) norm_res_row<false, true, false>(XRES + (size_t)m * DM, Y + (size_t)m * DM, a.g_ffn_post + DM, nullptr, a.out + (size_t)m * DM, nullptr); }

#ifdef PROBE
    xcd_barrier(bar);
#if PROBE == 1
    { LAS float* scr = (LAS float*)(lds + wave * 16384);
      if (bx >= 8) { const int cw_ = (bx - 8) * 8 + wave, ncw = (G - 8) * 8;
            cvt_matrix<0>(a.w_conv_in, DM, N_CI, WCI, 0, scr, cw_, ncw, lane);
            cvt_matrix<0>(a.w_conv_out, K_CO, DM, WCO, 0, scr, cw_, ncw, lane);
            cvt_matrix<2>(a.w_ffn_gate, DM, DFF, WGU, 0, scr, cw_, ncw, lane);
            cvt_matrix<3>(a.w_ffn_up, DM, DFF, WGU, 0, scr, cw_, ncw, lane);
            cvt_matrix<0>(a.w_ffn_down, DFF, DM, WD, 0, scr, cw_, ncw, lane);
            cvt_matrix<1>(a.w_attn_in, DM, N_AI, WAI, 0, scr, cw_, ncw, lane);
            cvt_matrix<0>(a.w_attn_out, K_AO, DM, WAO, 0, scr, cw_, ncw, lane);
            cvt_matrix<2>(a.w_ffn_gate + SZ_D, DM, DFF, WGU + SZ_GU, 0, scr, cw_, ncw, lane);
            cvt_matrix<3>(a.w_ffn_up + SZ_D, DM, DFF, WGU + SZ_GU, 0, scr, cw_, ncw, lane);
            cvt_matrix<0>(a.w_ffn_down + SZ_D, DFF, DM, WD + SZ_D, 0, scr, cw_, ncw, lane); } }
#elif PROBE == 8
    { pg8::Gemm g{ACT, WD, DFF, DFF, DFF}; pg8::StaticOrder S; S.init(SEQ, DM, G, bx);
      pg8::EpiStore E{Y, DM};
      pg8::gemm_phase<pg8::EpiStore, pg8::StaticOrder, true>(lds, g, S, E); }
#elif PROBE == 4
    { pg8::Gemm g{A2, WCO, K_CO, K_CO, K_CO}; pg8::StaticOrder S; S.init(SEQ, DM, G, bx);
      pg8::EpiStore E{Y, DM};
      pg8::gemm_phase<pg8::EpiStore, pg8::StaticOrder, true>(lds, g, S, E); }
#elif PROBE == 40
    { pg8::Gemm g{A2, WCO, K_CO, K_CO, K_CO}; pg8::SameTileOrder S; S.n = 2;
      pg8::EpiStore E{Y, DM};
      pg8::gemm_phase<pg8::EpiStore, pg8::SameTileOrder, true>(lds, g, S, E); }
#elif PROBE == 6
    { pg8::Gemm g{XN, WGU, DM, DM, DM}; pg8::StaticOrder S; S.init(SEQ, N_GU, G, bx);
      pg8::EpiFfn E{ACT, a.conv_ffn_w, HALOG, FIRSTG, FIRSTU, lds + RING_BYTES};
      pg8::gemm_phase<pg8::EpiFfn, pg8::StaticOrder, true>(lds, g, S, E); }
#elif PROBE == 5
    { float* scratch_x = (float*)(ws + WS_S);
      for (int m = gw; m < SEQ; m += ngw) norm_res_row<true, true, true>(a.x + (size_t)m * DM, Y + (size_t)m * DM, a.g_mix_post, a.g_ffn_pre, scratch_x + (size_t)m * DM, XN + (size_t)m * DM); }
#elif PROBE == 3
    { for (int u = bx; u < 4 * (SEQ / 128); u += G) { const int hd = u / (SEQ / 128), qb = u % (SEQ / 128);
            attn_unit<256, 16, false>(lds, H + (size_t)(128 * qb) * N_CI + 3 * CW + 256 * hd, N_CI, KV + 256 * hd, KV + MW + 256 * hd, 2 * MW, 0,
                                      A2 + (size_t)(128 * qb) * K_CO + CW + 256 * hd, K_CO, nullptr, 0.0625f); }
        conv_gate_phase(H, a.conv_mix_w, A2, gtid, nthreads); }
#endif
#endif
#undef IN
#undef SEAM
}

extern "C" void kernel_launch(void* const* d_in, const int* in_sizes, int n_in, void* d_out, int out_size, void* d_ws, size_t ws_size, hipStream_t stream) {
    static int grid = 0;
    if (grid == 0) {
        if (n_in != 18 || in_sizes[0] != SEQ * DM || out_size != SEQ * DM || ws_size < WS_END) { fprintf(stderr, "kernel_launch: unexpected shapes (n_in %d, in0 %d, out %d, ws %zu < %zu?)\n", n_in, n_in > 0 ? in_sizes[0] : -1, out_size, ws_size, (size_t)WS_END); grid = -1; return; }
        int dev = 0, cus = 0;
        if (hipGetDevice(&dev) != hipSuccess || hipDeviceGetAttribute(&cus, hipDeviceAttributeMultiprocessorCount, dev) != hipSuccess) { grid = -1; return; }
        if (hipFuncSetAttribute((const void*)fwd_kernel, hipFuncAttributeMaxDynamicSharedMemorySize, LDS_BYTES) != hipSuccess) { fprintf(stderr, "kernel_launch: hipFuncSetAttribute failed\n"); grid = -1; return; }
        int per_cu = 0;
        if (hipOccupancyMaxActiveBlocksPerMultiprocessor(&per_cu, (const void*)fwd_kernel, 512, LDS_BYTES) != hipSuccess || per_cu < 1) fprintf(stderr, "kernel_launch: occupancy query says %d\n", per_cu);
        (void)hipGetLastError();
        grid = cus;
        if (grid < 16) { fprintf(stderr, "kernel_launch: needs >= 16 CUs\n"); grid = -1; return; }
    }
    if (grid < 0) return;
    (void)hipMemsetAsync((char*)d_ws + WS_CTL, 0, CTL_ZERO_BYTES, stream);
    Args a{};
    a.x = (const float*)d_in[0]; a.mem = (const float*)d_in[1]; a.pos = (const int*)d_in[2]; a.g_mem = (const float*)d_in[3]; a.w_mem_kv = (const float*)d_in[4];
    a.g_mix_pre = (const float*)d_in[5]; a.g_mix_post = (const float*)d_in[6]; a.g_ffn_pre = (const float*)d_in[7]; a.g_ffn_post = (const float*)d_in[8];
    a.w_conv_in = (const float*)d_in[9]; a.conv_mix_w = (const float*)d_in[10]; a.w_conv_out = (const float*)d_in[11]; a.w_attn_in = (const float*)d_in[12]; a.w_attn_out = (const float*)d_in[13];
    a.w_ffn_gate = (const float*)d_in[14]; a.w_ffn_up = (const float*)d_in[15]; a.conv_ffn_w = (const float*)d_in[16]; a.w_ffn_down = (const float*)d_in[17];
    a.out = (float*)d_out; a.ws = (unsigned char*)d_ws;
#if ONE_LAUNCH
    a.ph_lo = 0; a.ph_hi = NPHASE;
    hipLaunchKernelGGL(fwd_kernel, dim3(grid), dim3(512), LDS_BYTES, stream, a);
#else
    for (int p = 0; p < NPHASE; ++p) { a.ph_lo = p; a.ph_hi = p + 1; hipLaunchKernelGGL(fwd_kernel, dim3(grid), dim3(512), LDS_BYTES, stream, a); }
#endif
}
```

Before: 6.524 ms.

## Pipeline dilated-attention K/V loads across units and prefetch FFN conv weights to LDS

The dilated attention phase becomes a loop over a block's consecutive units. It issues the V load after the QK step and the next unit's K/Q loads before the PV step, so global loads overlap compute instead of stalling at the start of every unit. The ConvFFN epilogue now takes its depthwise conv weights from a double-buffered LDS copy, fetched asynchronously with global_load_lds during the preceding GEMM tile. Its math is repacked into f32x2 FMAs, and DPP moves use bound_ctrl. The RoPE epilogue software-pipelines its cos/sin table loads one row ahead. The cost is more LDS, more register pressure and more complex barrier interplay.

```diff
diff --git a/kernel.hip b/kernel.hip
--- a/kernel.hip
+++ b/kernel.hip
@@ -103,7 +103,7 @@
 };
 
 struct EpiStore {
-    static constexpr bool PERM = true, AFTER_DRAIN = false;
+    static constexpr bool PERM = true, AFTER_DRAIN = false, PREFETCH = false;
     bf16_t* O; int ldc;
     __device__ __forceinline__ void operator()(const f32x4 (&acc)[2][2][4][2], const Unit& u, int wr, int wc, int fr, int fq) const {
         const int row0 = u.pm * BM + wr * 64 + fr, col0 = u.pn * BM + wc * 32 + 8 * fq;
@@ -118,7 +118,7 @@
     }
 };
 struct EpiQKV {
-    static constexpr bool PERM = true, AFTER_DRAIN = false;
+    static constexpr bool PERM = true, AFTER_DRAIN = false, PREFETCH = false;
     bf16_t* QKVL; bf16_t* QM; const float* cosT; const float* sinT;
     __device__ __forceinline__ void operator()(const f32x4 (&acc)[2][2][4][2], const Unit& u, int wr, int wc, int fr, int fq) const {
         const int colt = u.pn * BM;
@@ -147,75 +147,88 @@
                             *(u32x4*)(slab0 + ((size_t)bj * SEQ + rp) * HDIM + wc * 32 + 8 * fq) = w; } }
             } else {
                 const int x0 = wc * 32 + 8 * fq, hh = x0 >> 6, d0 = x0 & 63;
-#pragma unroll
-                for (int ai = 0; ai < 2; ++ai)
-#pragma unroll
-                    for (int m = 0; m < 4; ++m) { const int row = row0 + ai * HALF + m * 16; const int rp = ((row & dm1) << (13 - dsh)) + (row >> dsh);
-                        const f32x4 c0 = *(const f32x4*)(cosT + (size_t)row * 64 + d0), c1 = *(const f32x4*)(cosT + (size_t)row * 64 + d0 + 4);
-                        const f32x4 s0 = *(const f32x4*)(sinT + (size_t)row * 64 + d0), s1 = *(const f32x4*)(sinT + (size_t)row * 64 + d0 + 4);
-                        const f32x4 a0 = acc[ai][0][m][0], a1 = acc[ai][0][m][1], b0 = acc[ai][1][m][0], b1 = acc[ai][1][m][1];
-                        const f32x4 o10 = a0 * c0 - b0 * s0, o11 = a1 * c1 - b1 * s1, o20 = b0 * c0 + a0 * s0, o21 = b1 * c1 + a1 * s1;
-                        bf16_t* rowp = slab0 + ((size_t)hh * SEQ + rp) * HDIM + d0;
-                        u32x4 w; w.x = cvt_pk_bf16(o10[0], o10[1]); w.y = cvt_pk_bf16(o10[2], o10[3]); w.z = cvt_pk_bf16(o11[0], o11[1]); w.w = cvt_pk_bf16(o11[2], o11[3]);
-                        *(u32x4*)(rowp) = w;
-                        w.x = cvt_pk_bf16(o20[0], o20[1]); w.y = cvt_pk_bf16(o20[2], o20[3]); w.z = cvt_pk_bf16(o21[0], o21[1]); w.w = cvt_pk_bf16(o21[2], o21[3]);
-                        *(u32x4*)(rowp + 64) = w;
-                        asm volatile("" ::: "memory"); }
+                f32x4 tc[2][2], ts[2][2];
+                { const size_t o = (size_t)row0 * 64 + d0; tc[0][0] = *(const f32x4*)(cosT + o); tc[0][1] = *(const f32x4*)(cosT + o + 4); ts[0][0] = *(const f32x4*)(sinT + o); ts[0][1] = *(const f32x4*)(sinT + o + 4); }
+#pragma unroll
+                for (int k = 0; k < 8; ++k) { const int ai = k >> 2, m = k & 3; const int row = row0 + ai * HALF + m * 16; const int rp = ((row & dm1) << (13 - dsh)) + (row >> dsh);
+                    if (k < 7) { const int k2 = k + 1; const size_t o = (size_t)(row0 + (k2 >> 2) * HALF + (k2 & 3) * 16) * 64 + d0;
+                        tc[k2 & 1][0] = *(const f32x4*)(cosT + o); tc[k2 & 1][1] = *(const f32x4*)(cosT + o + 4); ts[k2 & 1][0] = *(const f32x4*)(sinT + o); ts[k2 & 1][1] = *(const f32x4*)(sinT + o + 4); }
+                    const f32x4 c0 = tc[k & 1][0], c1 = tc[k & 1][1], s0 = ts[k & 1][0], s1 = ts[k & 1][1];
+                    const f32x4 a0 = acc[ai][0][m][0], a1 = acc[ai][0][m][1], b0 = acc[ai][1][m][0], b1 = acc[ai][1][m][1];
+                    const f32x4 o10 = a0 * c0 - b0 * s0, o11 = a1 * c1 - b1 * s1, o20 = b0 * c0 + a0 * s0, o21 = b1 * c1 + a1 * s1;
+                    bf16_t* rowp = slab0 + ((size_t)hh * SEQ + rp) * HDIM + d0;
+                    u32x4 w; w.x = cvt_pk_bf16(o10[0], o10[1]); w.y = cvt_pk_bf16(o10[2], o10[3]); w.z = cvt_pk_bf16(o11[0], o11[1]); w.w = cvt_pk_bf16(o11[2], o11[3]);
+                    *(u32x4*)(rowp) = w;
+                    w.x = cvt_pk_bf16(o20[0], o20[1]); w.y = cvt_pk_bf16(o20[2], o20[3]); w.z = cvt_pk_bf16(o21[0], o21[1]); w.w = cvt_pk_bf16(o21[2], o21[3]);
+                    *(u32x4*)(rowp + 64) = w;
+                    asm volatile("" ::: "memory"); }
             }
         }
     }
 };
-__device__ __forceinline__ float dpp_ror1(float v) { return __builtin_bit_cast(float, __builtin_amdgcn_update_dpp(0, __builtin_bit_cast(int, v), 0x121, 0xf, 0xf, false)); }
-__device__ __forceinline__ float dpp_ror2(float v) { return __builtin_bit_cast(float, __builtin_amdgcn_update_dpp(0, __builtin_bit_cast(int, v), 0x122, 0xf, 0xf, false)); }
+typedef float f32x2 __attribute__((ext_vector_type(2)));
+__device__ __forceinline__ float dpp_ror1(float v) { return __builtin_bit_cast(float, __builtin_amdgcn_mov_dpp(__builtin_bit_cast(int, v), 0x121, 0xf, 0xf, true)); }
+__device__ __forceinline__ float dpp_ror2(float v) { return __builtin_bit_cast(float, __builtin_amdgcn_mov_dpp(__builtin_bit_cast(int, v), 0x122, 0xf, 0xf, true)); }
 struct EpiFfn {
-    static constexpr bool PERM = true, AFTER_DRAIN = false;
+    static constexpr bool PERM = true, AFTER_DRAIN = false, PREFETCH = true;
     bf16_t* ACT; const float* cw; float* HALOG; float* FIRSTG; float* FIRSTU; LAS unsigned char* xl;
-    __device__ __forceinline__ void operator()(const f32x4 (&acc)[2][2][4][2], const Unit& u, int wr, int wc, int fr, int fq) const {
+    __device__ __forceinline__ void prefetch(const Unit& u, int par, int wid, int lane) const {
+        if (wid == 0) {
+            LAS unsigned char* dst = xl + 4096 + par * 1536;
+            __builtin_amdgcn_global_load_lds((const unsigned*)(cw + (lane >> 5) * DFF + u.pn * 128 + (lane & 31) * 4), (LAS unsigned*)dst, 16, 0, 0);
+            if (lane < 32) __builtin_amdgcn_global_load_lds((const unsigned*)(cw + 2 * DFF + u.pn * 128 + lane * 4), (LAS unsigned*)(dst + 1024), 16, 0, 0);
+        }
+    }
+    __device__ __forceinline__ void operator()(const f32x4 (&acc)[2][2][4][2], const Unit& u, int wr, int wc, int fr, int fq, int par) const {
         const int ch0 = u.pn * 128 + wc * 32 + 8 * fq;
         LAS f32x4* hl = (LAS f32x4*)xl;
         if (fr >= 14) {
 #pragma unroll
             for (int ai = 0; ai < 2; ++ai) { const int idx = ((((ai * 2 + wr) * 4 + wc) * 2 + (fr - 14)) * 4 + fq) * 2; hl[idx] = acc[ai][0][3][0]; hl[idx + 1] = acc[ai][0][3][1]; }
         }
-        float w0[8], w1[8], w2[8];
-        { const f32x4 a0 = *(const f32x4*)(cw + ch0), a1 = *(const f32x4*)(cw + ch0 + 4), b0 = *(const f32x4*)(cw + DFF + ch0), b1 = *(const f32x4*)(cw + DFF + ch0 + 4), c0 = *(const f32x4*)(cw + 2 * DFF + ch0), c1 = *(const f32x4*)(cw + 2 * DFF + ch0 + 4);
-#pragma unroll
-          for (int i = 0; i < 4; ++i) { w0[i] = a0[i]; w0[4 + i] = a1[i]; w1[i] = b0[i]; w1[4 + i] = b1[i]; w2[i] = c0[i]; w2[4 + i] = c1[i]; } }
+        f32x2 w0[4], w1[4], w2[4];
+        { const LAS f32x4* wl = (const LAS f32x4*)(xl + 4096 + par * 1536) + (wc * 32 + 8 * fq) / 4;
+          const f32x4 a0 = wl[0], a1 = wl[1], b0 = wl[32], b1 = wl[33], c0 = wl[64], c1 = wl[65];
+          w0[0] = (f32x2){a0[0], a0[1]}; w0[1] = (f32x2){a0[2], a0[3]}; w0[2] = (f32x2){a1[0], a1[1]}; w0[3] = (f32x2){a1[2], a1[3]};
+          w1[0] = (f32x2){b0[0], b0[1]}; w1[1] = (f32x2){b0[2], b0[3]}; w1[2] = (f32x2){b1[0], b1[1]}; w1[3] = (f32x2){b1[2], b1[3]};
+          w2[0] = (f32x2){c0[0], c0[1]}; w2[1] = (f32x2){c0[2], c0[3]}; w2[2] = (f32x2){c1[0], c1[1]}; w2[3] = (f32x2){c1[2], c1[3]}; }
         asm volatile("s_waitcnt lgkmcnt(0)" ::: "memory"); __builtin_amdgcn_s_barrier(); asm volatile("" ::: "memory");
 #pragma unroll
         for (int ai = 0; ai < 2; ++ai) {
             const bool ext = (wr == 0 && ai == 0);
-            float x14[8], x15[8];
+            f32x2 r1p[4], r2p[4];
             if (ext) {
 #pragma unroll
-                for (int i = 0; i < 8; ++i) { x14[i] = 0.f; x15[i] = 0.f; }
+                for (int i = 0; i < 4; ++i) { r1p[i] = (f32x2){0.f, 0.f}; r2p[i] = (f32x2){0.f, 0.f}; }
             } else {
                 const int sai = (wr == 1) ? ai : 0, swr = (wr == 1) ? 0 : 1;
                 const int b = ((((sai * 2 + swr) * 4 + wc) * 2) * 4 + fq) * 2;
                 const f32x4 p0 = hl[b], p1 = hl[b + 1], q0 = hl[b + 8], q1 = hl[b + 9];
-#pragma unroll
-                for (int i = 0; i < 4; ++i) { x14[i] = p0[i]; x14[4 + i] = p1[i]; x15[i] = q0[i]; x15[4 + i] = q1[i]; }
+                const f32x4 s0 = (fr == 0) ? p0 : q0, s1 = (fr == 0) ? p1 : q1;
+                r1p[0] = (f32x2){q0[0], q0[1]}; r1p[1] = (f32x2){q0[2], q0[3]}; r1p[2] = (f32x2){q1[0], q1[1]}; r1p[3] = (f32x2){q1[2], q1[3]};
+                r2p[0] = (f32x2){s0[0], s0[1]}; r2p[1] = (f32x2){s0[2], s0[3]}; r2p[2] = (f32x2){s1[0], s1[1]}; r2p[3] = (f32x2){s1[2], s1[3]};
             }
-            float r1p[8], r2p[8];
-#pragma unroll
-            for (int i = 0; i < 8; ++i) { r1p[i] = x15[i]; r2p[i] = (fr == 0) ? x14[i] : x15[i]; }
 #pragma unroll
             for (int m = 0; m < 4; ++m) {
-                float cur[8], up[8], o[8];
-#pragma unroll
-                for (int i = 0; i < 4; ++i) { cur[i] = acc[ai][0][m][0][i]; cur[4 + i] = acc[ai][0][m][1][i]; up[i] = acc[ai][1][m][0][i]; up[4 + i] = acc[ai][1][m][1][i]; }
                 const int row = u.pm * BM + ai * HALF + wr * 64 + m * 16 + fr;
-#pragma unroll
-                for (int i = 0; i < 8; ++i) {
-                    const float r1 = dpp_ror1(cur[i]), r2 = dpp_ror2(cur[i]);
-                    const float p1 = (fr >= 1) ? r1 : r1p[i], p2 = (fr >= 2) ? r2 : r2p[i];
-                    const float g = w0[i] * p2 + w1[i] * p1 + w2[i] * cur[i];
-                    o[i] = g * __builtin_amdgcn_rcpf(1.0f + __builtin_amdgcn_exp2f(-1.4426950408889634f * g)) * up[i];
+                f32x2 o[4];
+#pragma unroll
+                for (int i = 0; i < 4; ++i) {
+                    const f32x2 cur = (f32x2){acc[ai][0][m][i >> 1][2 * (i & 1)], acc[ai][0][m][i >> 1][2 * (i & 1) + 1]};
+                    const f32x2 up = (f32x2){acc[ai][1][m][i >> 1][2 * (i & 1)], acc[ai][1][m][i >> 1][2 * (i & 1) + 1]};
+                    const f32x2 r1 = (f32x2){dpp_ror1(cur.x), dpp_ror1(cur.y)}, r2 = (f32x2){dpp_ror2(cur.x), dpp_ror2(cur.y)};
+                    const f32x2 p1 = (fr >= 1) ? r1 : r1p[i], p2 = (fr >= 2) ? r2 : r2p[i];
+                    const f32x2 g = __builtin_elementwise_fma(w0[i], p2, __builtin_elementwise_fma(w1[i], p1, w2[i] * cur));
+                    const f32x2 ng = g * -1.4426950408889634f;
+                    f32x2 e; e.x = __builtin_amdgcn_exp2f(ng.x); e.y = __builtin_amdgcn_exp2f(ng.y);
+                    const f32x2 d = e + 1.0f;
+                    f32x2 rc; rc.x = __builtin_amdgcn_rcpf(d.x); rc.y = __builtin_amdgcn_rcpf(d.y);
+                    o[i] = (g * rc) * up;
                     r1p[i] = r1; r2p[i] = r2;
                 }
                 const bool first2 = ext && m == 0 && fr < 2 && u.pm > 0;
                 if (!first2) {
-                    u32x4 w; w.x = cvt_pk_bf16(o[0], o[1]); w.y = cvt_pk_bf16(o[2], o[3]); w.z = cvt_pk_bf16(o[4], o[5]); w.w = cvt_pk_bf16(o[6], o[7]);
+                    u32x4 w; w.x = cvt_pk_bf16(o[0].x, o[0].y); w.y = cvt_pk_bf16(o[1].x, o[1].y); w.z = cvt_pk_bf16(o[2].x, o[2].y); w.w = cvt_pk_bf16(o[3].x, o[3].y);
                     *(u32x4*)(ACT + (size_t)row * DFF + ch0) = w;
                 } else {
                     float* fg = FIRSTG + (size_t)(u.pm * 2 + fr) * DFF + ch0; float* fu = FIRSTU + (size_t)(u.pm * 2 + fr) * DFF + ch0;
@@ -266,6 +279,7 @@
     bf16x8 At[4][2], B0[2][2], B1[2][2];
     const char* cA = (const char*)g.A + (size_t)cur.pm * tstepA; const char* cB = (const char*)g.Bt + (size_t)cur.pn * tstepB;
     S.a_ready(cur);
+    if constexpr (Epi::PREFETCH) E.prefetch(cur, 0, wid, lane);
     PG8_STAGE(PG8_SB(0, 0), cB, voffB); PG8_STAGE(PG8_SB(0, 1), cB + hstepB, voffB); PG8_STAGE(PG8_SA(0, 0), cA, voffA); PG8_STAGE(PG8_SA(0, 1), cA + hstepA, voffA);
     if (wr == 1) PG8_BAR;
     PG8_WAIT_V(2); PG8_BAR;
@@ -290,7 +304,8 @@
             PG8_WAIT_V(8); PG8_WAIT_L(0); PG8_BAR; PG8_MMA(1, 0, At, B0); PG8_MMA(1, 1, At, B1); PG8_BAR; PG8_SCHED;
         }
         if constexpr (ALIGN_EPI) { if (wr == 0) PG8_BAR; }
-        E(acc, cur, wr, wc, fr, fq); S.done(cur);
+        if constexpr (Epi::PREFETCH) { E(acc, cur, wr, wc, fr, fq, ui & 1); if (has_next) E.prefetch(nxt, (ui + 1) & 1, wid, lane); } else E(acc, cur, wr, wc, fr, fq);
+        S.done(cur);
         if (!has_next) break;
 #pragma unroll
         for (int a = 0; a < 2; ++a)
@@ -625,82 +640,96 @@
 }
 
 
-__device__ __forceinline__ void attn_dil_unit(LAS unsigned char* lds, const bf16_t* Qs, const bf16_t* Ks, const bf16_t* Vs, int valid_from, bf16_t* Os, float* lsep, float scale) {
+struct DilUnit { const bf16_t* qs; const bf16_t* ks; const bf16_t* vs; bf16_t* os; float* lse; int valid_from; };
+__device__ __forceinline__ DilUnit dil_unit(int u, const bf16_t* QKVL, bf16_t* OG, float* LSE) {
+    const int grp = u >> 10, rem = u & 1023, hd = rem >> 6, blk = rem & 63;
+    const int dsh = 2 * grp, nbr = 64 >> dsh, r = blk / nbr, nb = blk % nbr;
+    const size_t rowq = (size_t)r * (SEQ >> dsh) + 128 * nb;
+    DilUnit d;
+    d.qs = QKVL + ((size_t)((grp * 3 + 0) * NHEAD + hd) * SEQ + rowq) * HDIM;
+    d.ks = QKVL + ((size_t)((grp * 3 + 1) * NHEAD + hd) * SEQ + rowq) * HDIM - 128 * HDIM;
+    d.vs = QKVL + ((size_t)((grp * 3 + 2) * NHEAD + hd) * SEQ + rowq) * HDIM - 128 * HDIM;
+    d.os = OG + ((size_t)(grp * NHEAD + hd) * SEQ + rowq) * HDIM; d.lse = LSE + (size_t)(grp * NHEAD + hd) * SEQ + rowq; d.valid_from = (nb == 0) ? 128 : 0;
+    return d;
+}
+__device__ __forceinline__ void attn_dil_phase(LAS unsigned char* lds, const bf16_t* QKVL, bf16_t* OG, float* LSE, int u0, int nu, float scale) {
     constexpr int NT = 9, NC = 5, NDT = 8;
     const int tid = fresh_tid(), w = __builtin_amdgcn_readfirstlane(tid >> 6), lane = tid & 63, lq = lane & 15, g4 = lane >> 4;
     LAS unsigned char* Kl = lds; LAS unsigned char* Vl = lds + 65536;
+    if (nu <= 0) return;
     __syncthreads();
-#pragma unroll
-    for (int i = 0; i < 8; ++i) { const int row = 32 * w + 4 * i + g4;
-        __builtin_amdgcn_global_load_lds((const unsigned*)(Ks + (size_t)row * HDIM + ((lq ^ (row & 15)) << 3)), (LAS unsigned*)(Kl + (w * 8 + i) * 1024), 16, 0, 0);
-        __builtin_amdgcn_global_load_lds((const unsigned*)(Vs + (size_t)row * HDIM + ((lq ^ ((row & 7) << 1)) << 3)), (LAS unsigned*)(Vl + (w * 8 + i) * 1024), 16, 0, 0); }
+    DilUnit U = dil_unit(u0, QKVL, OG, LSE);
     bf16x8 qf[4];
-#pragma unroll
-    for (int c = 0; c < 4; ++c) qf[c] = *(const bf16x8*)(Qs + (size_t)(16 * w + lq) * HDIM + 32 * c + 8 * g4);
-    asm volatile("s_waitcnt vmcnt(0)" ::: "memory");
-    __syncthreads();
-    f32x4 s[NT];
-    { unsigned ko[4];
-#pragma unroll
-      for (int c = 0; c < 4; ++c) ko[c] = (unsigned)(((4 * c + g4) ^ lq) << 4);
-      const LAS unsigned char* kb = Kl + (16 * w + lq) * 256;
-#pragma unroll
-      for (int j = 0; j < NT; ++j) { s[j] = (f32x4){0.f, 0.f, 0.f, 0.f};
-#pragma unroll
-        for (int c = 0; c < 4; ++c) { const bf16x8 kf = *(const LAS bf16x8*)(kb + j * 4096 + ko[c]); s[j] = __builtin_amdgcn_mfma_f32_16x16x32_bf16(kf, qf[c], s[j], 0, 0, 0); } } }
-    const float NEG = -__builtin_inff();
-    float mx = NEG;
+#define DIL_LOAD_K(UU) do { _Pragma("unroll") for (int i = 0; i < 8; ++i) { const int row = 32 * w + 4 * i + g4; \
+        __builtin_amdgcn_global_load_lds((const unsigned*)((UU).ks + (size_t)row * HDIM + ((lq ^ (row & 15)) << 3)), (LAS unsigned*)(Kl + (w * 8 + i) * 1024), 16, 0, 0); } \
+        _Pragma("unroll") for (int c = 0; c < 4; ++c) qf[c] = *(const bf16x8*)((UU).qs + (size_t)(16 * w + lq) * HDIM + 32 * c + 8 * g4); } while (0)
+#define DIL_LOAD_V(UU) do { _Pragma("unroll") for (int i = 0; i < 8; ++i) { const int row = 32 * w + 4 * i + g4; \
+        __builtin_amdgcn_global_load_lds((const unsigned*)((UU).vs + (size_t)row * HDIM + ((lq ^ ((row & 7) << 1)) << 3)), (LAS unsigned*)(Vl + (w * 8 + i) * 1024), 16, 0, 0); } } while (0)
+    DIL_LOAD_K(U);
+    unsigned ko[4];
+#pragma unroll
+    for (int c = 0; c < 4; ++c) ko[c] = (unsigned)(((4 * c + g4) ^ lq) << 4);
+    const LAS unsigned char* kb = Kl + (16 * w + lq) * 256;
     const int qi = 16 * w + lq;
-#pragma unroll
-    for (int j = 0; j < NT; ++j)
-#pragma unroll
-        for (int e = 0; e < 4; ++e) { const int kr = 16 * (w + j) + 4 * g4 + e; const bool ok = (kr >= qi) && (kr <= qi + 128) && (kr >= valid_from); s[j][e] = ok ? s[j][e] : NEG; mx = fmaxf(mx, s[j][e]); }
-    mx = fmaxf(mx, __shfl_xor(mx, 16)); mx = fmaxf(mx, __shfl_xor(mx, 32));
-    const float c2 = scale * 1.4426950408889634f, mb = -mx * c2; float sum = 0.f;
-#pragma unroll
-    for (int j = 0; j < NT; ++j)
-#pragma unroll
-        for (int e = 0; e < 4; ++e) { const float p = __builtin_amdgcn_exp2f(fmaf(s[j][e], c2, mb)); s[j][e] = p; sum += p; }
-    sum += __shfl_xor(sum, 16); sum += __shfl_xor(sum, 32);
-    const float inv = 1.0f / sum;
-    bf16x8 pf[NC];
-#pragma unroll
-    for (int cc = 0; cc < NC; ++cc) { u32x4 wv; wv.x = cvt_pk_bf16(s[2 * cc][0], s[2 * cc][1]); wv.y = cvt_pk_bf16(s[2 * cc][2], s[2 * cc][3]);
-        if (2 * cc + 1 < NT) { wv.z = cvt_pk_bf16(s[(2 * cc + 1) % NT][0], s[(2 * cc + 1) % NT][1]); wv.w = cvt_pk_bf16(s[(2 * cc + 1) % NT][2], s[(2 * cc + 1) % NT][3]); } else { wv.z = 0u; wv.w = 0u; }
-        pf[cc] = __builtin_bit_cast(bf16x8, wv); }
-    f32x4 o[NDT];
-#pragma unroll
-    for (int dt = 0; dt < NDT; ++dt) o[dt] = (f32x4){0.f, 0.f, 0.f, 0.f};
     const int q4 = lq >> 2, p4 = lq & 3, kx = ((4 * g4 + q4) & 7) << 5;
     const unsigned vb = (unsigned)(size_t)Vl + (unsigned)((16 * w + 4 * g4 + q4) * 256 + ((p4 >> 1) << 4) + ((p4 & 1) << 3));
     unsigned va[NDT];
 #pragma unroll
     for (int dt = 0; dt < NDT; ++dt) va[dt] = vb + (unsigned)((dt << 5) ^ kx);
+    const float c2 = scale * 1.4426950408889634f;
+    for (int k = 0; k < nu; ++k) {
+        asm volatile("s_waitcnt vmcnt(0)" ::: "memory");
+        __syncthreads();
+        DIL_LOAD_V(U);
+        f32x4 s[NT];
+#pragma unroll
+        for (int j = 0; j < NT; ++j) { s[j] = (f32x4){0.f, 0.f, 0.f, 0.f};
+#pragma unroll
+            for (int c = 0; c < 4; ++c) { const bf16x8 kf = *(const LAS bf16x8*)(kb + j * 4096 + ko[c]); s[j] = __builtin_amdgcn_mfma_f32_16x16x32_bf16(kf, qf[c], s[j], 0, 0, 0); } }
+        const float NEG = -__builtin_inff();
+        float mx = NEG;
+#pragma unroll
+        for (int j = 0; j < NT; ++j)
+#pragma unroll
+            for (int e = 0; e < 4; ++e) { const int kr = 16 * (w + j) + 4 * g4 + e; const bool ok = (kr >= qi) && (kr <= qi + 128) && (kr >= U.valid_from); s[j][e] = ok ? s[j][e] : NEG; mx = fmaxf(mx, s[j][e]); }
+        mx = fmaxf(mx, __shfl_xor(mx, 16)); mx = fmaxf(mx, __shfl_xor(mx, 32));
+        const float mb = -mx * c2; float sum = 0.f;
+#pragma unroll
+        for (int j = 0; j < NT; ++j)
+#pragma unroll
+            for (int e = 0; e < 4; ++e) { const float p = __builtin_amdgcn_exp2f(fmaf(s[j][e], c2, mb)); s[j][e] = p; sum += p; }
+        sum += __shfl_xor(sum, 16); sum += __shfl_xor(sum, 32);
+        const float inv = __builtin_amdgcn_rcpf(sum);
+        bf16x8 pf[NC];
+#pragma unroll
+        for (int cc = 0; cc < NC; ++cc) { u32x4 wv; wv.x = cvt_pk_bf16(s[2 * cc][0], s[2 * cc][1]); wv.y = cvt_pk_bf16(s[2 * cc][2], s[2 * cc][3]);
+            if (2 * cc + 1 < NT) { wv.z = cvt_pk_bf16(s[(2 * cc + 1) % NT][0], s[(2 * cc + 1) % NT][1]); wv.w = cvt_pk_bf16(s[(2 * cc + 1) % NT][2], s[(2 * cc + 1) % NT][3]); } else { wv.z = 0u; wv.w = 0u; }
+            pf[cc] = __builtin_bit_cast(bf16x8, wv); }
+        asm volatile("s_waitcnt vmcnt(0)" ::: "memory");
+        __syncthreads();
+        bf16_t* const os = U.os; float* const lsep = U.lse;
+        if (k + 1 < nu) { U = dil_unit(u0 + k + 1, QKVL, OG, LSE); DIL_LOAD_K(U); }
+        f32x4 o[NDT];
+#pragma unroll
+        for (int dt = 0; dt < NDT; ++dt) o[dt] = (f32x4){0.f, 0.f, 0.f, 0.f};
 #define TRRD(dst, addr, off) asm volatile("ds_read_b64_tr_b16 %0, %1 offset:%2" : "=&v"(dst) : "v"(addr), "i"(off) : "memory")
-#pragma unroll
-    for (int cc = 0; cc < NC; ++cc) {
-        const int o0 = cc * 32 * 256, o1 = (2 * cc + 1 < NT) ? o0 + 16 * 256 : o0;
-#pragma unroll
-        for (int d4 = 0; d4 < NDT; d4 += 4) {
-            s16x4 a0, a1, a2, a3, b0, b1, b2, b3;
-            if (cc == 0) { TRRD(a0, va[d4 + 0], 0 * 8192); TRRD(b0, va[d4 + 0], 0 * 8192 + 4096); TRRD(a1, va[d4 + 1], 0 * 8192); TRRD(b1, va[d4 + 1], 0 * 8192 + 4096); TRRD(a2, va[d4 + 2], 0 * 8192); TRRD(b2, va[d4 + 2], 0 * 8192 + 4096); TRRD(a3, va[d4 + 3], 0 * 8192); TRRD(b3, va[d4 + 3], 0 * 8192 + 4096); }
-            if (cc == 1) { TRRD(a0, va[d4 + 0], 1 * 8192); TRRD(b0, va[d4 + 0], 1 * 8192 + 4096); TRRD(a1, va[d4 + 1], 1 * 8192); TRRD(b1, va[d4 + 1], 1 * 8192 + 4096); TRRD(a2, va[d4 + 2], 1 * 8192); TRRD(b2, va[d4 + 2], 1 * 8192 + 4096); TRRD(a3, va[d4 + 3], 1 * 8192); TRRD(b3, va[d4 + 3], 1 * 8192 + 4096); }
-            if (cc == 2) { TRRD(a0, va[d4 + 0], 2 * 8192); TRRD(b0, va[d4 + 0], 2 * 8192 + 4096); TRRD(a1, va[d4 + 1], 2 * 8192); TRRD(b1, va[d4 + 1], 2 * 8192 + 4096); TRRD(a2, va[d4 + 2], 2 * 8192); TRRD(b2, va[d4 + 2], 2 * 8192 + 4096); TRRD(a3, va[d4 + 3], 2 * 8192); TRRD(b3, va[d4 + 3], 2 * 8192 + 4096); }
-            if (cc == 3) { TRRD(a0, va[d4 + 0], 3 * 8192); TRRD(b0, va[d4 + 0], 3 * 8192 + 4096); TRRD(a1, va[d4 + 1], 3 * 8192); TRRD(b1, va[d4 + 1], 3 * 8192 + 4096); TRRD(a2, va[d4 + 2], 3 * 8192); TRRD(b2, va[d4 + 2], 3 * 8192 + 4096); TRRD(a3, va[d4 + 3], 3 * 8192); TRRD(b3, va[d4 + 3], 3 * 8192 + 4096); }
-            if (cc == 4) { TRRD(a0, va[d4 + 0], 4 * 8192); TRRD(b0, va[d4 + 0], 4 * 8192); TRRD(a1, va[d4 + 1], 4 * 8192); TRRD(b1, va[d4 + 1], 4 * 8192); TRRD(a2, va[d4 + 2], 4 * 8192); TRRD(b2, va[d4 + 2], 4 * 8192); TRRD(a3, va[d4 + 3], 4 * 8192); TRRD(b3, va[d4 + 3], 4 * 8192); }
-            (void)o0; (void)o1;
-            asm volatile("s_waitcnt lgkmcnt(0)" ::: "memory"); __builtin_amdgcn_sched_barrier(0);
-            o[d4 + 0] = __builtin_amdgcn_mfma_f32_16x16x32_bf16((bf16x8){a0[0], a0[1], a0[2], a0[3], b0[0], b0[1], b0[2], b0[3]}, pf[cc], o[d4 + 0], 0, 0, 0);
-            o[d4 + 1] = __builtin_amdgcn_mfma_f32_16x16x32_bf16((bf16x8){a1[0], a1[1], a1[2], a1[3], b1[0], b1[1], b1[2], b1[3]}, pf[cc], o[d4 + 1], 0, 0, 0);
-            o[d4 + 2] = __builtin_amdgcn_mfma_f32_16x16x32_bf16((bf16x8){a2[0], a2[1], a2[2], a2[3], b2[0], b2[1], b2[2], b2[3]}, pf[cc], o[d4 + 2], 0, 0, 0);
-            o[d4 + 3] = __builtin_amdgcn_mfma_f32_16x16x32_bf16((bf16x8){a3[0], a3[1], a3[2], a3[3], b3[0], b3[1], b3[2], b3[3]}, pf[cc], o[d4 + 3], 0, 0, 0);
-        }
-    }
+#define DIL_PV(CC, OA, OB) do { _Pragma("unroll") for (int d4 = 0; d4 < NDT; d4 += 4) { s16x4 a0, a1, a2, a3, b0, b1, b2, b3; \
+            TRRD(a0, va[d4 + 0], OA); TRRD(b0, va[d4 + 0], OB); TRRD(a1, va[d4 + 1], OA); TRRD(b1, va[d4 + 1], OB); TRRD(a2, va[d4 + 2], OA); TRRD(b2, va[d4 + 2], OB); TRRD(a3, va[d4 + 3], OA); TRRD(b3, va[d4 + 3], OB); \
+            asm volatile("s_waitcnt lgkmcnt(0)" ::: "memory"); __builtin_amdgcn_sched_barrier(0); \
+            o[d4 + 0] = __builtin_amdgcn_mfma_f32_16x16x32_bf16((bf16x8){a0[0], a0[1], a0[2], a0[3], b0[0], b0[1], b0[2], b0[3]}, pf[CC], o[d4 + 0], 0, 0, 0); \
+            o[d4 + 1] = __builtin_amdgcn_mfma_f32_16x16x32_bf16((bf16x8){a1[0], a1[1], a1[2], a1[3], b1[0], b1[1], b1[2], b1[3]}, pf[CC], o[d4 + 1], 0, 0, 0); \
+            o[d4 + 2] = __builtin_amdgcn_mfma_f32_16x16x32_bf16((bf16x8){a2[0], a2[1], a2[2], a2[3], b2[0], b2[1], b2[2], b2[3]}, pf[CC], o[d4 + 2], 0, 0, 0); \
+            o[d4 + 3] = __builtin_amdgcn_mfma_f32_16x16x32_bf16((bf16x8){a3[0], a3[1], a3[2], a3[3], b3[0], b3[1], b3[2], b3[3]}, pf[CC], o[d4 + 3], 0, 0, 0); } } while (0)
+        DIL_PV(0, 0 * 8192, 0 * 8192 + 4096); DIL_PV(1, 1 * 8192, 1 * 8192 + 4096); DIL_PV(2, 2 * 8192, 2 * 8192 + 4096); DIL_PV(3, 3 * 8192, 3 * 8192 + 4096); DIL_PV(4, 4 * 8192, 4 * 8192);
+#undef DIL_PV
 #undef TRRD
-    bf16_t* orow = Os + (size_t)qi * HDIM + 4 * g4;
-#pragma unroll
-    for (int dt = 0; dt < NDT; ++dt) { u32x2 wv; wv.x = cvt_pk_bf16(o[dt][0] * inv, o[dt][1] * inv); wv.y = cvt_pk_bf16(o[dt][2] * inv, o[dt][3] * inv); *(u32x2*)(orow + 16 * dt) = wv; }
-    if (g4 == 0) lsep[qi] = mx * scale + __logf(sum);
+        bf16_t* orow = os + (size_t)qi * HDIM + 4 * g4;
+#pragma unroll
+        for (int dt = 0; dt < NDT; ++dt) { u32x2 wv; wv.x = cvt_pk_bf16(o[dt][0] * inv, o[dt][1] * inv); wv.y = cvt_pk_bf16(o[dt][2] * inv, o[dt][3] * inv); *(u32x2*)(orow + 16 * dt) = wv; }
+        if (g4 == 0) lsep[qi] = mx * scale + __logf(sum);
+    }
+#undef DIL_LOAD_K
+#undef DIL_LOAD_V
 }
 
 struct Args {
@@ -815,17 +844,8 @@
     }
     SEAM(10);
     if (IN(11)) {
-        const int per = (3 * 16 * 64 + G - 1) / G;
-        for (int k = 0; k < per; ++k) {
-            const int u = bx * per + k; if (u >= 3 * 16 * 64) break;
-            const int grp = u >> 10, rem = u & 1023, hd = rem >> 6, blk = rem & 63;
-            const int dsh = 2 * grp, nbr = 64 >> dsh, r = blk / nbr, nb = blk % nbr;
-            const size_t rowq = (size_t)r * (SEQ >> dsh) + 128 * nb;
-            const bf16_t* qs = QKVL + ((size_t)((grp * 3 + 0) * NHEAD + hd) * SEQ + rowq) * HDIM;
-            const bf16_t* ks = QKVL + ((size_t)((grp * 3 + 1) * NHEAD + hd) * SEQ + rowq) * HDIM - 128 * HDIM;
-            const bf16_t* vs = QKVL + ((size_t)((grp * 3 + 2) * NHEAD + hd) * SEQ + rowq) * HDIM - 128 * HDIM;
-            attn_dil_unit(lds, qs, ks, vs, nb == 0 ? 128 : 0, OG + ((size_t)(grp * NHEAD + hd) * SEQ + rowq) * HDIM, LSE + (size_t)(grp * NHEAD + hd) * SEQ + rowq, 0.08838834764831845f);
-        }
+        { const int per = (3 * 16 * 64 + G - 1) / G, u0 = bx * per; int nu = 3 * 16 * 64 - u0; nu = nu > per ? per : nu;
+          attn_dil_phase(lds, QKVL, OG, LSE, u0, nu, 0.08838834764831845f); }
         for (int u = bx; u < 4 * (SEQ / 128); u += G) { const int hd = u / (SEQ / 128), qb = u % (SEQ / 128);
             attn_unit<256, 16, false>(lds, QM + (size_t)(128 * qb) * MW + 256 * hd, MW, KV + 256 * hd, KV + MW + 256 * hd, 2 * MW, 0,
                                       A2 + (size_t)(128 * qb) * K_AO + GW + 256 * hd, K_AO, nullptr, 0.0625f); }
```

After: 6.475 ms. About the same (-0.7%).
